# Performance work log

Hardware: AMD Instinct MI355X
Metric: run time of the kernel (lower is better)

The kernel has to match this reference:

```python
"""One inference step (DEPTH=2 layers) of a hybrid causal decoder trunk, run for a prompt group and a sample group that share the same parameters.

Layer (sandwich norm, parallel gated branches):
  h = RMSNorm(x)
  one combined input projection h @ w_in -> [GDN q|k|v|z|beta|alpha, dilated-attn q|k|v (3 groups x 4 heads), pool channels, 3 merge gates]
  A: gated DeltaNet (causal short conv width 4 + SiLU on q/k/v, L2-normed q/k, per-head decay, chunked delta rule, gated RMSNorm output)
  B: dilated sliding-window attention, groups (128,1),(512,4),(2048,16), keys gathered by stride, NoPE; group outputs combined per head slot weighted by their softmax denominators
  C: multi-scale trailing mean pooling (windows 2/4/8/16 on 4 channel groups) minus the token, per-group linear map, per-channel scale
  merged = sum_i sigmoid(gate_i) * (branch_i @ w_br_i);  x = x + RMSNorm(merged @ w_out)
  x = x + RMSNorm(SwiGLU(RMSNorm(x)))

Inputs:
  x_prompt (BATCH, SEQ, D_MODEL); x_sample (DEC_BATCH, DEC_SEQ, D_MODEL)
  cache_win1 (DEPTH, DEC_BATCH, min(128, PAST_LEN), 2, H_G, HD_B)   k/v rows (index 0 = k, 1 = v) of group (128,1)
  cache_win2 (DEPTH, DEC_BATCH, min(512, PAST_LEN), 2, H_G, HD_B)   group (512,4)
  cache_win3 (DEPTH, DEC_BATCH, min(2048, PAST_LEN), 2, H_G, HD_B)  group (2048,16)
  state_gdn  (DEPTH, DEC_BATCH, H_A, DK_A, DV_A)   gated-delta matrix state
  state_conv (DEPTH, DEC_BATCH, CONV_K-1, CONV_CH)  last pre-conv q/k/v rows
  state_pool (DEPTH, DEC_BATCH, POOL_HIST, C_POOL)  last pool-input rows
  weights, each with a leading DEPTH axis.
Returns the tuple
  (y_prompt (BATCH, SEQ, D_MODEL), y_sample (DEC_BATCH, DEC_SEQ, D_MODEL),
   win1_prompt (DEPTH, BATCH, min(128, SEQ), 2, H_G, HD_B), win2_prompt (.., min(512, SEQ), ..), win3_prompt (.., min(2048, SEQ), ..),
   gdn_prompt (DEPTH, BATCH, H_A, DK_A, DV_A), conv_prompt (DEPTH, BATCH, CONV_K-1, CONV_CH), pool_prompt (DEPTH, BATCH, POOL_HIST, C_POOL),
   win1_sample (DEPTH, DEC_BATCH, min(128, PAST_LEN+DEC_SEQ), 2, H_G, HD_B), win2_sample, win3_sample,
   gdn_sample (DEPTH, DEC_BATCH, H_A, DK_A, DV_A), conv_sample (DEPTH, DEC_BATCH, CONV_K-1, CONV_CH), pool_sample (DEPTH, DEC_BATCH, POOL_HIST, C_POOL))
"""
import jax, jax.numpy as jnp
from jax import lax
import numpy as np

D_MODEL = 2048
BATCH = 4
SEQ = 2048
DEPTH = 2
DEC_BATCH = 32
DEC_SEQ = 4
PAST_LEN = 8192

H_A = 8
DK_A = 128
DV_A = 128
QK_A = H_A * DK_A
V_A = H_A * DV_A
CONV_K = 4
CONV_CH = 2 * QK_A + V_A
GDN_CHUNK = 64
DIL_GROUPS = ((128, 1), (512, 4), (2048, 16))
N_GROUPS = len(DIL_GROUPS)
H_G = 4
HD_B = 128
QKV_B = N_GROUPS * H_G * HD_B
OUT_B = H_G * HD_B
Q_BLOCK = 128
POOL_WINDOWS = (2, 4, 8, 16)
C_POOL = 1024
CG = C_POOL // len(POOL_WINDOWS)
POOL_HIST = max(POOL_WINDOWS) - 1
D_FF = ((8 * D_MODEL + 3 * 256 - 1) // (3 * 256)) * 256
EPS = 1e-6
L2_EPS = 1e-6
IN_SPLITS = (QK_A, QK_A, V_A, V_A, H_A, H_A, QKV_B, QKV_B, QKV_B, C_POOL, D_MODEL, D_MODEL, D_MODEL)
N_IN = sum(IN_SPLITS)


def _rms_norm(x, gain):
    xf = x.astype(jnp.float32)
    y = xf * lax.rsqrt(jnp.mean(xf * xf, axis=-1, keepdims=True) + EPS)
    return (y * gain.astype(jnp.float32)).astype(x.dtype)


def _split(x, sizes):
    cuts = [int(c) for c in np.cumsum(sizes)[:-1]]
    return jnp.split(x, cuts, axis=-1)


def _l2norm(x):
    return x * lax.rsqrt(jnp.sum(x * x, axis=-1, keepdims=True) + L2_EPS)


def _causal_conv(hist, u, w):
    T = u.shape[1]
    xp = jnp.concatenate([hist.astype(u.dtype), u], axis=1)
    out = xp[:, 0:T] * w[0]
    for j in range(1, CONV_K):
        out = out + xp[:, j:j + T] * w[j]
    return out, xp[:, -(CONV_K - 1):]


def _gdn_chunked(q, k, v, g, beta, s0, chunk):
    Bn, T, H, DK = q.shape
    DV = v.shape[-1]
    N = T // chunk

    def blocks(t):
        return t.reshape(Bn, N, chunk, H, t.shape[-1]).transpose(1, 0, 3, 2, 4)

    qc, kc, vc = blocks(q), blocks(k), blocks(v)
    gc = jnp.cumsum(g.reshape(Bn, N, chunk, H).transpose(1, 0, 3, 2), axis=-1)
    bc = beta.reshape(Bn, N, chunk, H).transpose(1, 0, 3, 2)
    incl = jnp.tril(jnp.ones((chunk, chunk), dtype=bool))
    strict = jnp.tril(jnp.ones((chunk, chunk), dtype=bool), k=-1)
    diff = gc[..., :, None] - gc[..., None, :]
    decay = jnp.where(incl, jnp.exp(jnp.where(incl, diff, 0.0)), 0.0)
    kb = kc * bc[..., None]
    lower = jnp.where(strict, jnp.einsum('nbhid,nbhjd->nbhij', kb, kc) * decay, 0.0)
    eye = jnp.eye(chunk, dtype=jnp.float32)
    tinv = lax.linalg.triangular_solve(eye + lower, jnp.broadcast_to(eye, lower.shape), left_side=True, lower=True)
    u = tinv @ (vc * bc[..., None])
    w = tinv @ (kb * jnp.exp(gc)[..., None])
    a_intra = jnp.where(incl, jnp.einsum('nbhid,nbhjd->nbhij', qc, kc) * decay, 0.0)

    def step(s, xs):
        qi, ki, ui, wi, gi, ai = xs
        v_new = ui - wi @ s
        o = (qi * jnp.exp(gi)[..., None]) @ s + ai @ v_new
        g_last = gi[..., -1]
        s = s * jnp.exp(g_last)[..., None, None] + jnp.einsum('bhcd,bhce->bhde', ki * jnp.exp(g_last[..., None] - gi)[..., None], v_new)
        return s, o

    s_final, o = lax.scan(step, s0, (qc, kc, u, w, gc, a_intra))
    o = o.transpose(1, 0, 3, 2, 4).reshape(Bn, T, H, DV)
    return o, s_final


def _dilated_group(q, k, v, q_idx, dil, n_back):
    dist = jnp.arange(n_back + 1) * dil
    idx = q_idx[:, None] - dist[None, :]
    valid = idx >= 0
    idx = jnp.maximum(idx, 0)
    kg = k[:, idx].astype(jnp.float32)
    vg = v[:, idx].astype(jnp.float32)
    s = jnp.einsum('bqhd,bqjhd->bqhj', q.astype(jnp.float32), kg) * (HD_B ** -0.5)
    s = jnp.where(valid[None, :, None, :], s, -jnp.inf)
    m = jnp.max(s, axis=-1)
    p = jnp.exp(s - m[..., None])
    return jnp.einsum('bqhj,bqjhd->bqhd', p, vg), m, jnp.sum(p, axis=-1)


def _dilated_mixture(qs, ks, vs, q_idxs):
    parts = [_dilated_group(q, k, v, qi, dil, win // dil)
             for q, k, v, qi, (win, dil) in zip(qs, ks, vs, q_idxs, DIL_GROUPS)]
    m_all = jnp.stack([pt[1] for pt in parts])
    e = jnp.exp(m_all - jnp.max(m_all, axis=0))
    num = sum(e[i][..., None] * parts[i][0] for i in range(N_GROUPS))
    den = sum(e[i] * parts[i][2] for i in range(N_GROUPS))
    return num / den[..., None]


def _dilated_prompt(q, k, v):
    Bn, S = q.shape[:2]
    nb = S // Q_BLOCK
    qb = q.reshape(Bn, nb, Q_BLOCK, N_GROUPS, H_G, HD_B).transpose(1, 0, 2, 3, 4, 5)
    k_g = [k[:, :, gi] for gi in range(N_GROUPS)]
    v_g = [v[:, :, gi] for gi in range(N_GROUPS)]

    def blk(args):
        i, qi = args
        q_idx = i * Q_BLOCK + jnp.arange(Q_BLOCK)
        return _dilated_mixture([qi[:, :, gi] for gi in range(N_GROUPS)], k_g, v_g, [q_idx] * N_GROUPS)

    o = lax.map(blk, (jnp.arange(nb), qb))
    return o.transpose(1, 0, 2, 3, 4).reshape(Bn, S, H_G, HD_B)


def _multiscale_pool(hist, u, pos):
    T = u.shape[1]
    xp = jnp.concatenate([hist.astype(u.dtype), u], axis=1)
    xf = xp.astype(jnp.float32)
    csum = jnp.concatenate([jnp.zeros_like(xf[:, :1]), jnp.cumsum(xf, axis=1)], axis=1)
    end = csum[:, POOL_HIST + 1:POOL_HIST + 1 + T]
    means = []
    for gi, win in enumerate(POOL_WINDOWS):
        ch = slice(gi * CG, (gi + 1) * CG)
        start = csum[:, POOL_HIST + 1 - win:POOL_HIST + 1 - win + T, ch]
        cnt = jnp.minimum(win, pos + 1).astype(jnp.float32)[None, :, None]
        means.append((end[..., ch] - start) / cnt)
    mixed = jnp.concatenate(means, axis=-1) - xf[:, POOL_HIST:]
    return mixed.astype(u.dtype), xp[:, -POOL_HIST:]


def _layer(x, lp, hist, prompt):
    (w_in, conv_w, a_log, dt_bias, gdn_gain, w_pool, pool_scale,
     w_br_a, w_br_b, w_br_c, w_out, w_gu, w_down,
     g_pre_mix, g_post_mix, g_pre_ffn, g_post_ffn) = lp
    conv_hist, s0, pool_hist, win_hists = hist
    Bn, T, _ = x.shape
    dt = x.dtype
    h = _rms_norm(x, g_pre_mix)
    (qa, ka, va, za, ba, aa, qb, kb, vb, uc, ga, gb, gc) = _split(h @ w_in, IN_SPLITS)

    qkv, conv_new = _causal_conv(conv_hist, jnp.concatenate([qa, ka, va], axis=-1), conv_w)
    qkv = jax.nn.silu(qkv).astype(jnp.float32)
    q, k, v = _split(qkv, (QK_A, QK_A, V_A))
    q = _l2norm(q.reshape(Bn, T, H_A, DK_A)) * (DK_A ** -0.5)
    k = _l2norm(k.reshape(Bn, T, H_A, DK_A))
    v = v.reshape(Bn, T, H_A, DV_A)
    beta = jax.nn.sigmoid(ba.astype(jnp.float32))
    g = -jnp.exp(a_log.astype(jnp.float32)) * jax.nn.softplus(aa.astype(jnp.float32) + dt_bias.astype(jnp.float32))
    chunk = GDN_CHUNK if prompt else T
    o, s_new = _gdn_chunked(q, k, v, g, beta, s0.astype(jnp.float32), chunk)
    o = o * lax.rsqrt(jnp.mean(o * o, axis=-1, keepdims=True) + EPS) * gdn_gain.astype(jnp.float32)
    o = o * jax.nn.silu(za.astype(jnp.float32).reshape(Bn, T, H_A, DV_A))
    out_a = o.reshape(Bn, T, V_A).astype(dt)

    qb = qb.reshape(Bn, T, N_GROUPS, H_G, HD_B)
    kb = kb.reshape(Bn, T, N_GROUPS, H_G, HD_B)
    vb = vb.reshape(Bn, T, N_GROUPS, H_G, HD_B)
    kv_new = [jnp.stack([kb[:, :, gi], vb[:, :, gi]], axis=2) for gi in range(N_GROUPS)]
    if prompt:
        ob = _dilated_prompt(qb, kb, vb)
        kv_all = kv_new
    else:
        kv_all = [jnp.concatenate([win_hists[gi].astype(dt), kv_new[gi]], axis=1) for gi in range(N_GROUPS)]
        q_idxs = [kv.shape[1] - T + jnp.arange(T) for kv in kv_all]
        ob = _dilated_mixture([qb[:, :, gi] for gi in range(N_GROUPS)],
                              [kv[:, :, 0] for kv in kv_all], [kv[:, :, 1] for kv in kv_all], q_idxs)
    win_new = [kv_all[gi][:, -win:] for gi, (win, _) in enumerate(DIL_GROUPS)]
    out_b = ob.reshape(Bn, T, OUT_B).astype(dt)

    pos = jnp.arange(T) + (0 if prompt else PAST_LEN)
    pooled, pool_new = _multiscale_pool(pool_hist, uc, pos)
    oc = jnp.einsum('btgc,gcd->btgd', pooled.reshape(Bn, T, len(POOL_WINDOWS), CG), w_pool).reshape(Bn, T, C_POOL) * pool_scale

    merged = (jax.nn.sigmoid(ga) * (out_a @ w_br_a)
              + jax.nn.sigmoid(gb) * (out_b @ w_br_b)
              + jax.nn.sigmoid(gc) * (oc @ w_br_c))
    x = x + _rms_norm(merged @ w_out, g_post_mix)

    gate, up = _split(_rms_norm(x, g_pre_ffn) @ w_gu, (D_FF, D_FF))
    x = x + _rms_norm((jax.nn.silu(gate) * up) @ w_down, g_post_ffn)
    return x, (win_new[0], win_new[1], win_new[2], s_new.astype(dt), conv_new, pool_new)


def setup_inputs(seed: int = 0) -> dict:
    key = jax.random.key(seed)
    ks = jax.random.split(key, 32)
    f32 = jnp.float32

    def nrm(k, shape, s=1.0):
        return jax.random.normal(k, shape, f32) * s

    wb = [min(win, PAST_LEN) for win, _ in DIL_GROUPS]
    return {
        'x_prompt': nrm(ks[0], (BATCH, SEQ, D_MODEL)),
        'x_sample': nrm(ks[1], (DEC_BATCH, DEC_SEQ, D_MODEL)),
        'cache_win1': nrm(ks[2], (DEPTH, DEC_BATCH, wb[0], 2, H_G, HD_B)),
        'cache_win2': nrm(ks[3], (DEPTH, DEC_BATCH, wb[1], 2, H_G, HD_B)),
        'cache_win3': nrm(ks[4], (DEPTH, DEC_BATCH, wb[2], 2, H_G, HD_B)),
        'state_gdn': nrm(ks[5], (DEPTH, DEC_BATCH, H_A, DK_A, DV_A), 0.1),
        'state_conv': nrm(ks[6], (DEPTH, DEC_BATCH, CONV_K - 1, CONV_CH)),
        'state_pool': nrm(ks[7], (DEPTH, DEC_BATCH, POOL_HIST, C_POOL)),
        'w_in': nrm(ks[8], (DEPTH, D_MODEL, N_IN), D_MODEL ** -0.5),
        'conv_w': nrm(ks[9], (DEPTH, CONV_K, CONV_CH), CONV_K ** -0.5),
        'a_log': jnp.log(jax.random.uniform(ks[10], (DEPTH, H_A), f32, 1.0, 16.0)),
        'dt_bias': jnp.log(jnp.expm1(jax.random.uniform(ks[11], (DEPTH, H_A), f32, 1e-3, 0.1))),
        'gdn_gain': 1.0 + nrm(ks[12], (DEPTH, DV_A), 0.02),
        'w_pool': nrm(ks[13], (DEPTH, len(POOL_WINDOWS), CG, CG), CG ** -0.5),
        'pool_scale': 1.0 + nrm(ks[14], (DEPTH, C_POOL), 0.02),
        'w_br_a': nrm(ks[15], (DEPTH, V_A, D_MODEL), V_A ** -0.5),
        'w_br_b': nrm(ks[16], (DEPTH, OUT_B, D_MODEL), OUT_B ** -0.5),
        'w_br_c': nrm(ks[17], (DEPTH, C_POOL, D_MODEL), C_POOL ** -0.5),
        'w_out': nrm(ks[18], (DEPTH, D_MODEL, D_MODEL), D_MODEL ** -0.5),
        'w_gu': nrm(ks[19], (DEPTH, D_MODEL, 2 * D_FF), D_MODEL ** -0.5),
        'w_down': nrm(ks[20], (DEPTH, D_FF, D_MODEL), D_FF ** -0.5),
        'g_pre_mix': 1.0 + nrm(ks[21], (DEPTH, D_MODEL), 0.02),
        'g_post_mix': 1.0 + nrm(ks[22], (DEPTH, D_MODEL), 0.02),
        'g_pre_ffn': 1.0 + nrm(ks[23], (DEPTH, D_MODEL), 0.02),
        'g_post_ffn': 1.0 + nrm(ks[24], (DEPTH, D_MODEL), 0.02),
    }


def reference(x_prompt, x_sample, cache_win1, cache_win2, cache_win3, state_gdn, state_conv, state_pool,
              w_in, conv_w, a_log, dt_bias, gdn_gain, w_pool, pool_scale, w_br_a, w_br_b, w_br_c,
              w_out, w_gu, w_down, g_pre_mix, g_post_mix, g_pre_ffn, g_post_ffn):
    yp, ys = x_prompt, x_sample
    bp = x_prompt.shape[0]
    dt = x_prompt.dtype
    new_p, new_s = [], []
    for l in range(DEPTH):
        lp = (w_in[l], conv_w[l], a_log[l], dt_bias[l], gdn_gain[l], w_pool[l], pool_scale[l],
              w_br_a[l], w_br_b[l], w_br_c[l], w_out[l], w_gu[l], w_down[l],
              g_pre_mix[l], g_post_mix[l], g_pre_ffn[l], g_post_ffn[l])
        hist_p = (jnp.zeros((bp, CONV_K - 1, CONV_CH), dt),
                  jnp.zeros((bp, H_A, DK_A, DV_A), jnp.float32),
                  jnp.zeros((bp, POOL_HIST, C_POOL), dt),
                  None)
        yp, st_p = _layer(yp, lp, hist_p, True)
        hist_s = (state_conv[l], state_gdn[l], state_pool[l], (cache_win1[l], cache_win2[l], cache_win3[l]))
        ys, st_s = _layer(ys, lp, hist_s, False)
        new_p.append(st_p)
        new_s.append(st_s)
    pw1, pw2, pw3, pgdn, pconv, ppool = [jnp.stack([st[i] for st in new_p], axis=0) for i in range(6)]
    sw1, sw2, sw3, sgdn, sconv, spool = [jnp.stack([st[i] for st in new_s], axis=0) for i in range(6)]
    return (yp, ys, pw1, pw2, pw3, pgdn, pconv, ppool, sw1, sw2, sw3, sgdn, sconv, spool)
```

## Files before the change

kernel.hip:

```cpp
#include <hip/hip_runtime.h>
#include <cstdio>
#include <cstdint>

#ifndef MK_ONE_LAUNCH
#define MK_ONE_LAUNCH 1
#endif

#define GAS __attribute__((address_space(1)))
#define CAS __attribute__((address_space(4)))
typedef const float* cfp_t;
#define LAS __attribute__((address_space(3)))
typedef unsigned short bf16;
typedef unsigned v4u __attribute__((ext_vector_type(4)));
typedef unsigned v2u __attribute__((ext_vector_type(2)));
typedef float f32x4 __attribute__((ext_vector_type(4)));
typedef float f32x2 __attribute__((ext_vector_type(2)));
typedef short bf16x8 __attribute__((ext_vector_type(8)));

constexpr int D = 2048, BATCH = 4, SEQ = 2048, DEPTH = 2, DB = 32, DS = 4;
constexpr int MP = BATCH * SEQ;
constexpr int MS = DB * DS;
constexpr int MV = MP + MS;
constexpr int MT = 8448;
constexpr int HA = 8, CONVCH = 3072;
constexpr int CPOOL = 1024, PHIST = 15;
constexpr int DFF = 5632;
constexpr int NIN_SRC = 15888, NIN = 15872;
constexpr int PC_ZA = 3072, PC_QB = 4096, PC_KB = 5632, PC_VB = 7168, PC_UC = 8704, PC_GATE = 9728;
constexpr float EPS = 1e-6f;
constexpr size_t O_YP = 0, O_YS = O_YP + (size_t)MP * D, O_PW1 = O_YS + (size_t)MS * D;
constexpr size_t O_PW2 = O_PW1 + (size_t)2 * 4 * 128 * 1024, O_PW3 = O_PW2 + (size_t)2 * 4 * 512 * 1024, O_PGDN = O_PW3 + (size_t)2 * 4 * 2048 * 1024;
constexpr size_t O_PCONV = O_PGDN + (size_t)2 * 4 * 8 * 16384, O_PPOOL = O_PCONV + (size_t)2 * 4 * 3 * 3072, O_SW1 = O_PPOOL + (size_t)2 * 4 * 15 * 1024;
constexpr size_t O_SW2 = O_SW1 + (size_t)2 * 32 * 128 * 1024, O_SW3 = O_SW2 + (size_t)2 * 32 * 512 * 1024, O_SGDN = O_SW3 + (size_t)2 * 32 * 2048 * 1024;
constexpr size_t O_SCONV = O_SGDN + (size_t)2 * 32 * 8 * 16384, O_SPOOL = O_SCONV + (size_t)2 * 32 * 3 * 3072, O_END = O_SPOOL + (size_t)2 * 32 * 15 * 1024;
static_assert(O_END == 226426880ull, "output size");

constexpr size_t WS_CTL = 0, CTL_BYTES = 1u << 20;
constexpr size_t SZ_WIN = (size_t)NIN * D * 2, SZ_WBRA = (size_t)D * 1024 * 2, SZ_WBRB = (size_t)D * 512 * 2, SZ_WBRC = (size_t)D * 1024 * 2, SZ_WPOOL = (size_t)4 * 256 * 256 * 2;
constexpr size_t SZ_WOUT = (size_t)D * D * 2, SZ_WGU = (size_t)2 * DFF * D * 2, SZ_WDOWN = (size_t)D * DFF * 2;
constexpr size_t WO_IN = 0, WO_BRA = WO_IN + SZ_WIN, WO_BRB = WO_BRA + SZ_WBRA, WO_BRC = WO_BRB + SZ_WBRB, WO_POOL = WO_BRC + SZ_WBRC, WO_OUT = WO_POOL + SZ_WPOOL;
constexpr size_t WO_GU = WO_OUT + SZ_WOUT, WO_DOWN = WO_GU + SZ_WGU, WL_BYTES = WO_DOWN + SZ_WDOWN;
constexpr size_t WS_W = CTL_BYTES;
constexpr size_t WS_H = WS_W + 2 * WL_BYTES;
constexpr size_t WS_PROJ = WS_H + (size_t)MT * D * 2;
constexpr size_t WS_GB = WS_PROJ + (size_t)MT * NIN * 2;
constexpr size_t WS_TOK = WS_GB + (size_t)MT * 16 * 4;
constexpr size_t WS_QN = WS_TOK + (size_t)MT * 8 * 16;
constexpr size_t WS_KN = WS_QN + (size_t)MT * 1024 * 2;
constexpr size_t WS_VV = WS_KN + (size_t)MT * 1024 * 2;
constexpr size_t WS_ORAW = WS_VV + (size_t)MT * 1024 * 2;
constexpr size_t WS_POOLED = WS_ORAW + (size_t)MT * 1024 * 4;
constexpr size_t WS_OUTA = WS_POOLED + (size_t)MT * 1024 * 2;
constexpr size_t WS_OUTB = WS_OUTA + (size_t)MT * 1024 * 2;
constexpr size_t WS_OC = WS_OUTB + (size_t)MT * 512 * 2;
constexpr size_t WS_MERGED = WS_OC + (size_t)MT * 1024 * 2;
constexpr size_t WS_Y = WS_MERGED + (size_t)MT * D * 2;
constexpr size_t WS_X1 = WS_Y + (size_t)MT * D * 2;
constexpr size_t WS_X2 = WS_X1 + (size_t)MT * D * 4;
constexpr size_t WS_ACT = WS_X2 + (size_t)MT * D * 4;
constexpr size_t WS_VT = WS_ACT + (size_t)MT * DFF * 2;
constexpr size_t WS_OBG = WS_VT + (size_t)BATCH * 3 * 4 * 128 * 2048 * 2;
constexpr size_t WS_AST = WS_OBG + (size_t)6 * MV * 512 * 2;
constexpr size_t WS_END = WS_AST + (size_t)6 * MV * 4 * 8;
static_assert(WS_END < 2000000000ull, "workspace");

namespace pg8 {
#define PG8_LAS __attribute__((address_space(3)))
typedef unsigned short bf16_t;
typedef unsigned u32x4 __attribute__((ext_vector_type(4)));
constexpr int BM = 256, BK = 64, HALF = 128, HTB = HALF * BK * 2, STAGE_BYTES = 8 * HTB, NXCD = 8, WGM = 8;
__host__ __device__ __forceinline__ int lds_byte(int r, int c) { const int st = (r >> 4) * 2 + (c >> 5), rr = r & 15, cc = c & 31, ob = rr * 64 + cc * 2; return st * 1024 + (ob ^ (((ob >> 9) & 1) << 5)); }
__host__ __device__ __forceinline__ void stage_rc(int b, int& R, int& C) { const int st = b / 1024, sb = b % 1024, swz = sb ^ (((sb >> 9) & 1) << 5); R = (st >> 1) * 16 + swz / 64; C = (st & 1) * 32 + (swz % 64) / 2; }
__host__ __device__ __forceinline__ int perm32(int rho) { const int n = rho >> 4, i = rho & 15; return 8 * (i >> 2) + 4 * n + (i & 3); }
struct Unit { int pm, pn; };
struct Gemm { const bf16_t* A; const bf16_t* Bt; int lda, ldb, K; int a_pn_step; };
struct StaticOrder {
    int nM, nN, nwg, G, c;
    __host__ __device__ void init(int M, int N, int G_, int c_) { nM = M / BM; nN = N / BM; nwg = nM * nN; G = G_; c = c_; }
    __host__ __device__ bool next(int i, Unit& u) const {
        const long L = (long)i * G + c; if (L >= nwg) return false;
        int wgid = (int)L; { const int q = nwg / NXCD, r = nwg % NXCD, xcd = wgid % NXCD, off = wgid / NXCD; wgid = (xcd < r ? xcd * (q + 1) : r * (q + 1) + (xcd - r) * q) + off; }
        const int nig = WGM * nN, gid = wgid / nig, fm = gid * WGM, gsz = (nM - fm) < WGM ? (nM - fm) : WGM;
        u.pm = fm + ((wgid % nig) % gsz); u.pn = (wgid % nig) / gsz; return true;
    }
    __device__ __forceinline__ void a_ready(const Unit&) const {}
    __device__ __forceinline__ void done(const Unit&) const {}
};
__device__ __forceinline__ unsigned cvt_pk_bf16(float lo, float hi) { unsigned r; asm volatile("v_cvt_pk_bf16_f32 %0, %1, %2" : "=v"(r) : "v"(lo), "v"(hi)); return r; }

template <class Epi, class Sched, bool ALIGN_EPI = true>
__device__ __forceinline__ void gemm_phase(PG8_LAS unsigned char* lds, const Gemm g, const Sched& S, const Epi& E) {
    int tid = threadIdx.x; asm volatile("" : "+v"(tid));
    const int wid = __builtin_amdgcn_readfirstlane(tid >> 6), lane = tid & 63, wr = wid >> 2, wc = wid & 3, fr = lane & 15, fq = lane >> 4;
    int K = g.K; asm volatile("" : "+s"(K));
    const int nt = K / BK;
    unsigned voffA[2], voffB[2];
#pragma unroll
    for (int i = 0; i < 2; ++i) { int R, C; stage_rc(tid * 16 + i * 8192, R, C); const int Rb = ((R & ~31) + perm32(R & 31));
        voffA[i] = (unsigned)(R * g.lda + C) * 2u; voffB[i] = (unsigned)(Rb * g.ldb + C) * 2u; }
    const size_t kstep = (size_t)(BK * 2);
    const size_t hstepA = (size_t)HALF * g.lda * 2, hstepB = (size_t)HALF * g.ldb * 2;
    const size_t tstepA = 2 * hstepA, tstepB = 2 * hstepB;
    const unsigned ldsw = (unsigned)wid * 1024u;
    const int aoff = lds_byte(wr * 64 + fr, fq * 8), boff = lds_byte(wc * 32 + fr, fq * 8);
#define PG8_SA(b, h) (((b) * 2 + (h)) * HTB)
#define PG8_SB(b, h) ((4 + (b) * 2 + (h)) * HTB)
#define PG8_STAGE(bufoff, gbase, voff) do { _Pragma("unroll") for (int _i = 0; _i < 2; ++_i) \
        __builtin_amdgcn_global_load_lds((const unsigned*)((const char*)(gbase) + (voff)[_i]), (PG8_LAS unsigned*)(lds + (bufoff) + ldsw + _i * 8192), 16, 0, 0); } while (0)
#define PG8_LDA(dst, b, h) do { _Pragma("unroll") for (int m = 0; m < 4; ++m) _Pragma("unroll") for (int k = 0; k < 2; ++k) dst[m][k] = *(const PG8_LAS bf16x8*)(lds + PG8_SA(b, h) + aoff + m * 2048 + k * 1024); } while (0)
#define PG8_LDB(dst, b, h) do { _Pragma("unroll") for (int n = 0; n < 2; ++n) _Pragma("unroll") for (int k = 0; k < 2; ++k) dst[n][k] = *(const PG8_LAS bf16x8*)(lds + PG8_SB(b, h) + boff + n * 2048 + k * 1024); } while (0)
#define PG8_MMA(ai, bj, At, Bt) do { __builtin_amdgcn_s_setprio(1); _Pragma("unroll") for (int m = 0; m < 4; ++m) _Pragma("unroll") for (int n = 0; n < 2; ++n) _Pragma("unroll") for (int k = 0; k < 2; ++k) \
        acc[ai][bj][m][n] = __builtin_amdgcn_mfma_f32_16x16x32_bf16(Bt[n][k], At[m][k], acc[ai][bj][m][n], 0, 0, 0); __builtin_amdgcn_s_setprio(0); } while (0)
#define PG8_WAIT_V(n) asm volatile("s_waitcnt vmcnt(" #n ")" ::: "memory")
#define PG8_WAIT_L(n) asm volatile("s_waitcnt lgkmcnt(" #n ")" ::: "memory")
#define PG8_BAR __builtin_amdgcn_s_barrier()
#define PG8_SCHED __builtin_amdgcn_sched_barrier(0)
    Unit cur, nxt; int ui = 0;
    if (!S.next(0, cur)) return;
    f32x4 acc[2][2][4][2];
#pragma unroll
    for (int a = 0; a < 2; ++a)
#pragma unroll
        for (int b = 0; b < 2; ++b)
#pragma unroll
            for (int m = 0; m < 4; ++m)
#pragma unroll
                for (int n = 0; n < 2; ++n) acc[a][b][m][n] = (f32x4){0.f, 0.f, 0.f, 0.f};
    bf16x8 At[4][2], B0[2][2], B1[2][2];
    const char* cA = (const char*)g.A + (size_t)cur.pm * tstepA + (size_t)cur.pn * (size_t)g.a_pn_step; const char* cB = (const char*)g.Bt + (size_t)cur.pn * tstepB;
    S.a_ready(cur);
    PG8_STAGE(PG8_SB(0, 0), cB, voffB); PG8_STAGE(PG8_SB(0, 1), cB + hstepB, voffB); PG8_STAGE(PG8_SA(0, 0), cA, voffA); PG8_STAGE(PG8_SA(0, 1), cA + hstepA, voffA);
    if (wr == 1) PG8_BAR;
    PG8_WAIT_V(2); PG8_BAR;
    PG8_STAGE(PG8_SB(1, 0), cB + kstep, voffB); PG8_STAGE(PG8_SA(1, 0), cA + kstep, voffA); PG8_STAGE(PG8_SB(1, 1), cB + hstepB + kstep, voffB);
    PG8_WAIT_V(6); PG8_BAR;
    for (;;) {
        const bool has_next = S.next(ui + 1, nxt);
        const char* nA = has_next ? (const char*)g.A + (size_t)nxt.pm * tstepA + (size_t)nxt.pn * (size_t)g.a_pn_step : cA; const char* nB = has_next ? (const char*)g.Bt + (size_t)nxt.pn * tstepB : cB;
        for (int t = 0; t < nt; t += 2) {
            const bool last = (t == nt - 2);
            const char* a1 = cA + (size_t)(t + 1) * kstep;
            const char* a2 = last ? nA : cA + (size_t)(t + 2) * kstep; const char* b2 = last ? nB : cB + (size_t)(t + 2) * kstep;
            const char* a3 = a2 + kstep; const char* b3 = b2 + kstep;
            if (last && has_next) S.a_ready(nxt);
            PG8_LDB(B0, 0, 0); PG8_LDB(B1, 0, 1); PG8_SCHED; PG8_LDA(At, 0, 0); PG8_STAGE(PG8_SA(1, 1), a1 + hstepA, voffA);
            PG8_WAIT_V(8); PG8_WAIT_L(0); PG8_BAR; PG8_MMA(0, 0, At, B0); PG8_MMA(0, 1, At, B1); PG8_BAR; PG8_SCHED;
            PG8_LDA(At, 0, 1); PG8_STAGE(PG8_SB(0, 0), b2, voffB); PG8_STAGE(PG8_SB(0, 1), b2 + hstepB, voffB); PG8_STAGE(PG8_SA(0, 0), a2, voffA);
            PG8_WAIT_V(8); PG8_WAIT_L(0); PG8_BAR; PG8_MMA(1, 0, At, B0); PG8_MMA(1, 1, At, B1); PG8_BAR; PG8_SCHED;
            PG8_LDB(B0, 1, 0); PG8_LDB(B1, 1, 1); PG8_SCHED; PG8_LDA(At, 1, 0); PG8_STAGE(PG8_SA(0, 1), a2 + hstepA, voffA);
            PG8_WAIT_V(8); PG8_WAIT_L(0); PG8_BAR; PG8_MMA(0, 0, At, B0); PG8_MMA(0, 1, At, B1); PG8_BAR; PG8_SCHED;
            PG8_LDA(At, 1, 1); PG8_STAGE(PG8_SB(1, 0), b3, voffB); PG8_STAGE(PG8_SB(1, 1), b3 + hstepB, voffB); PG8_STAGE(PG8_SA(1, 0), a3, voffA);
            PG8_WAIT_V(8); PG8_WAIT_L(0); PG8_BAR; PG8_MMA(1, 0, At, B0); PG8_MMA(1, 1, At, B1); PG8_BAR; PG8_SCHED;
        }
        if constexpr (ALIGN_EPI) { if (wr == 0) PG8_BAR; }
        E(acc, cur, wr, wc, fr, fq); S.done(cur);
        if (!has_next) break;
#pragma unroll
        for (int a = 0; a < 2; ++a)
#pragma unroll
            for (int b = 0; b < 2; ++b)
#pragma unroll
                for (int m = 0; m < 4; ++m)
#pragma unroll
                    for (int n = 0; n < 2; ++n) acc[a][b][m][n] = (f32x4){0.f, 0.f, 0.f, 0.f};
        cur = nxt; cA = nA; cB = nB; ++ui;
        if constexpr (ALIGN_EPI) { if (wr == 1) PG8_BAR; }
    }
    PG8_WAIT_V(0);
    if constexpr (!ALIGN_EPI) { if (wr == 0) PG8_BAR; }
    PG8_BAR;
#undef PG8_SA
#undef PG8_SB
#undef PG8_STAGE
#undef PG8_LDA
#undef PG8_LDB
#undef PG8_MMA
#undef PG8_WAIT_V
#undef PG8_WAIT_L
#undef PG8_BAR
#undef PG8_SCHED
}
}

#define LDS_WAIT() asm volatile("s_waitcnt lgkmcnt(0)" ::: "memory")
#define VM_WAIT() asm volatile("s_waitcnt vmcnt(0)" ::: "memory")
__device__ __forceinline__ unsigned f2bf(float f) { unsigned u = __builtin_bit_cast(unsigned, f); return (u + 0x7fffu + ((u >> 16) & 1u)) >> 16; }
typedef __bf16 bf16v2 __attribute__((ext_vector_type(2)));
__device__ __forceinline__ unsigned pk2(float lo, float hi) { const f32x2 v = {lo, hi}; return __builtin_bit_cast(unsigned, __builtin_convertvector(v, bf16v2)); }
__device__ __forceinline__ float bf_lo(unsigned u) { return __builtin_bit_cast(float, u << 16); }
__device__ __forceinline__ float bf_hi(unsigned u) { return __builtin_bit_cast(float, u & 0xffff0000u); }
__device__ __forceinline__ float bf1(bf16 b) { return __builtin_bit_cast(float, ((unsigned)b) << 16); }
__device__ __forceinline__ void unpack8(const v4u u, float (&x)[8]) { x[0] = bf_lo(u.x); x[1] = bf_hi(u.x); x[2] = bf_lo(u.y); x[3] = bf_hi(u.y); x[4] = bf_lo(u.z); x[5] = bf_hi(u.z); x[6] = bf_lo(u.w); x[7] = bf_hi(u.w); }
__device__ __forceinline__ v4u pack8(const float (&x)[8]) { v4u o; o.x = pk2(x[0], x[1]); o.y = pk2(x[2], x[3]); o.z = pk2(x[4], x[5]); o.w = pk2(x[6], x[7]); return o; }
__device__ __forceinline__ float wave_sum(float v) {
#pragma unroll
    for (int o = 1; o < 64; o <<= 1) v += __shfl_xor(v, o);
    return v;
}
__device__ __forceinline__ float wave_max(float v) {
#pragma unroll
    for (int o = 1; o < 64; o <<= 1) v = fmaxf(v, __shfl_xor(v, o));
    return v;
}
__device__ __forceinline__ float sigm(float x) { return 1.f / (1.f + __expf(-x)); }
__device__ __forceinline__ float silu(float x) { return x / (1.f + __expf(-x)); }

#define XB_TMO      128
#define XB_XCNT(j)  (256  + 64 * (j))
#define XB_XSUB(j)  (1280 + 64 * (j))
#define XB_XGEN(j)  (2304 + 64 * (j))
#define XB_TOP      3328
#define XB_TOPGEN   3392
#define XCD_BAR_WORDS 3456
#define XB_SPIN_CAP (1u << 18)
__device__ __forceinline__ unsigned xb_ld(unsigned* p)              { return __hip_atomic_load(p, __ATOMIC_RELAXED, __HIP_MEMORY_SCOPE_AGENT); }
__device__ __forceinline__ unsigned xb_add(unsigned* p, unsigned v) { return __hip_atomic_fetch_add(p, v, __ATOMIC_RELAXED, __HIP_MEMORY_SCOPE_AGENT); }
__device__ __forceinline__ unsigned xb_xcc_id() { return (unsigned)__builtin_amdgcn_s_getreg((3 << 11) | 20) & 0xFu; }
#define XB_SPIN(cond, bar) do { unsigned _sp = 0; while (cond) { __builtin_amdgcn_s_sleep(1); \
    if ((++_sp & 255u) == 0u) { if (xb_ld(&(bar)[XB_TMO])) break; if (_sp > XB_SPIN_CAP) { atomicAdd(&(bar)[XB_TMO], 1u); break; } } } } while (0)
struct XcdBarrier { unsigned* bar; unsigned x; volatile LAS unsigned* st; };
__device__ __forceinline__ XcdBarrier xcd_barrier_post(unsigned* bar, volatile LAS unsigned* st) {
    XcdBarrier b; b.bar = bar; b.x = xb_xcc_id(); b.st = st;
    if (threadIdx.x == 0) (void)xb_add(&bar[XB_XCNT(b.x)], 1u);
    return b;
}
__device__ __forceinline__ void xcd_barrier_complete(unsigned* bar, unsigned x, unsigned& nloc, unsigned& nx) {
    const unsigned G = gridDim.x * gridDim.y * gridDim.z;
    unsigned sum, cnt, mine, sp = 0u;
    for (;;) {
        sum = 0u; cnt = 0u; mine = 0u;
#pragma unroll
        for (unsigned j = 0; j < 16; ++j) { const unsigned c = xb_ld(&bar[XB_XCNT(j)]); sum += c; cnt += (c > 0u) ? 1u : 0u; mine = (j == x) ? c : mine; }
        if (sum == G) break;
        __builtin_amdgcn_s_sleep(1);
        if ((++sp & 255u) == 0u) { if (xb_ld(&bar[XB_TMO])) break; if (sp > XB_SPIN_CAP) { atomicAdd(&bar[XB_TMO], 1u); break; } }
    }
    nloc = mine > 0u ? mine : 1u; nx = cnt > 0u ? cnt : 1u;
}
__device__ __forceinline__ void xcd_barrier(const XcdBarrier& b) {
    asm volatile("s_waitcnt vmcnt(0)" ::: "memory");
    __syncthreads();
    if (threadIdx.x == 0) {
        unsigned* bar = b.bar;
        __builtin_amdgcn_s_waitcnt(0);
        unsigned nloc = b.st[0], nx = b.st[1];
        if (nloc == 0u) { xcd_barrier_complete(bar, b.x, nloc, nx); b.st[0] = nloc; b.st[1] = nx; }
        const unsigned old = xb_add(&bar[XB_XSUB(b.x)], 1u);
        const unsigned gen = old / nloc;
        if (old + 1u == (gen + 1u) * nloc) {
            __builtin_amdgcn_fence(__ATOMIC_RELEASE, "agent");
            asm volatile("s_waitcnt vmcnt(0)" ::: "memory");
            const unsigned og = xb_add(&bar[XB_TOP], 1u);
            const unsigned tg = og / nx;
            if (og + 1u == (tg + 1u) * nx) xb_add(&bar[XB_TOPGEN], 1u);
            else XB_SPIN(xb_ld(&bar[XB_TOPGEN]) == tg, bar);
            __builtin_amdgcn_fence(__ATOMIC_ACQUIRE, "agent");
            xb_add(&bar[XB_XGEN(b.x)], 1u);
            asm volatile("s_waitcnt vmcnt(0)" ::: "memory");
        } else {
            XB_SPIN(xb_ld(&bar[XB_XGEN(b.x)]) == gen, bar);
            __builtin_amdgcn_fence(__ATOMIC_ACQUIRE, "agent");
            asm volatile("s_waitcnt vmcnt(0)" ::: "memory");
        }
    }
    __syncthreads();
}

constexpr int NWAVES = 8;
constexpr int RING_BYTES = 131072, LDSCTL_OFF = RING_BYTES, MISC_OFF = LDSCTL_OFF + 320, LDS_BYTES = 147456;
constexpr int CW_BAR = 4096;

struct Args { const float* in[25]; float* out; unsigned char* ws; int ph_lo, ph_hi; };
struct Frame {
    LAS unsigned char* lds;
    int tid, lane, wave, vcu, G;
    const CAS cfp_t* in; float* out; unsigned char* ws;
};

__device__ __forceinline__ int launder(int x) { asm volatile("" : "+v"(x)); return x; }
template <class T> __device__ __forceinline__ T* launder_p(T* p) { asm volatile("" : "+s"(p)); return p; }
__device__ __forceinline__ const CAS cfp_t* launder_k(const CAS cfp_t* p) { asm volatile("" : "+s"(p)); return p; }
#define RELANE(F0) Frame F = F0; F.lane = launder(F0.lane); F.tid = launder(F0.tid)

struct EpiStore {
    bf16* O; int ldc; int sig_pn;
    __device__ __forceinline__ void operator()(const f32x4 (&acc)[2][2][4][2], const pg8::Unit& u, int wr, int wc, int fr, int fq) const {
        const int row0 = u.pm * 256 + wr * 64 + fr, col0 = u.pn * 256 + wc * 32 + 8 * fq; const bool sg = u.pn >= sig_pn;
#pragma unroll
        for (int ai = 0; ai < 2; ++ai)
#pragma unroll
            for (int m = 0; m < 4; ++m) { bf16* rowp = O + (size_t)(row0 + ai * 128 + m * 16) * ldc + col0;
#pragma unroll
                for (int bj = 0; bj < 2; ++bj) { f32x4 v0 = acc[ai][bj][m][0], v1 = acc[ai][bj][m][1];
                    if (sg) {
#pragma unroll
                        for (int j = 0; j < 4; ++j) { v0[j] = sigm(v0[j]); v1[j] = sigm(v1[j]); } }
                    v4u w; w.x = pg8::cvt_pk_bf16(v0[0], v0[1]); w.y = pg8::cvt_pk_bf16(v0[2], v0[3]); w.z = pg8::cvt_pk_bf16(v1[0], v1[1]); w.w = pg8::cvt_pk_bf16(v1[2], v1[3]);
                    *(v4u*)(rowp + bj * 128) = w; } }
    }
};
template <bool ACCUM> struct EpiMerge {
    bf16* O; const bf16* gate;
    __device__ __forceinline__ void operator()(const f32x4 (&acc)[2][2][4][2], const pg8::Unit& u, int wr, int wc, int fr, int fq) const {
        const int row0 = u.pm * 256 + wr * 64 + fr, col0 = u.pn * 256 + wc * 32 + 8 * fq;
#pragma unroll
        for (int ai = 0; ai < 2; ++ai)
#pragma unroll
            for (int m = 0; m < 4; ++m) { const int row = row0 + ai * 128 + m * 16; bf16* rowp = O + (size_t)row * D + col0; const bf16* gp = gate + (size_t)row * NIN + col0;
#pragma unroll
                for (int bj = 0; bj < 2; ++bj) {
                    float gv[8]; unpack8(*(const v4u*)(gp + bj * 128), gv);
                    float o[8];
#pragma unroll
                    for (int j = 0; j < 4; ++j) { o[j] = acc[ai][bj][m][0][j] * gv[j]; o[4 + j] = acc[ai][bj][m][1][j] * gv[4 + j]; }
                    if (ACCUM) { float p[8]; unpack8(*(const v4u*)(rowp + bj * 128), p);
#pragma unroll
                        for (int j = 0; j < 8; ++j) o[j] += p[j]; }
                    v4u w; w.x = pg8::cvt_pk_bf16(o[0], o[1]); w.y = pg8::cvt_pk_bf16(o[2], o[3]); w.z = pg8::cvt_pk_bf16(o[4], o[5]); w.w = pg8::cvt_pk_bf16(o[6], o[7]);
                    *(v4u*)(rowp + bj * 128) = w; }
                asm volatile("" ::: "memory"); }
    }
};
struct EpiSwiglu {
    bf16* O;
    __device__ __forceinline__ void operator()(const f32x4 (&acc)[2][2][4][2], const pg8::Unit& u, int wr, int wc, int fr, int fq) const {
        const int row0 = u.pm * 256 + wr * 64 + fr, col0 = u.pn * 128 + wc * 32 + 8 * fq;
#pragma unroll
        for (int ai = 0; ai < 2; ++ai)
#pragma unroll
            for (int m = 0; m < 4; ++m) { bf16* rowp = O + (size_t)(row0 + ai * 128 + m * 16) * DFF + col0;
                float o[8];
#pragma unroll
                for (int j = 0; j < 4; ++j) { o[j] = silu(acc[ai][0][m][0][j]) * acc[ai][1][m][0][j]; o[4 + j] = silu(acc[ai][0][m][1][j]) * acc[ai][1][m][1][j]; }
                v4u w; w.x = pg8::cvt_pk_bf16(o[0], o[1]); w.y = pg8::cvt_pk_bf16(o[2], o[3]); w.z = pg8::cvt_pk_bf16(o[4], o[5]); w.w = pg8::cvt_pk_bf16(o[6], o[7]);
                *(v4u*)rowp = w; }
    }
};

__device__ __forceinline__ void transpose_item(const float* W, int ldw, int src_col0, int k0, bf16* WT, int ldt, int dst_row0, LAS float* scr, int lane, const float* rscale = nullptr) {
#pragma unroll 8
    for (int i = 0; i < 32; ++i) { const int kk = 2 * i + (lane >> 5); scr[kk * 33 + (lane & 31)] = W[(size_t)(k0 + kk) * ldw + src_col0 + (lane & 31)]; }
    LDS_WAIT(); asm volatile("" ::: "memory");
    const int c = lane & 7;
#pragma unroll
    for (int j = 0; j < 4; ++j) { const int n = (lane >> 3) + 8 * j; const LAS float* s = scr + (8 * c) * 33 + n; const float m = rscale ? rscale[n] : 1.f;
        v4u o; o.x = pk2(s[0 * 33] * m, s[1 * 33] * m); o.y = pk2(s[2 * 33] * m, s[3 * 33] * m); o.z = pk2(s[4 * 33] * m, s[5 * 33] * m); o.w = pk2(s[6 * 33] * m, s[7 * 33] * m);
        *(v4u*)(WT + (size_t)(dst_row0 + n) * ldt + k0 + 8 * c) = o; }
    LDS_WAIT(); asm volatile("" ::: "memory");
}
constexpr int IT_IN = 32 * 496, IT_BRA = 16 * 64, IT_BRB = 8 * 64, IT_BRC = 16 * 64, IT_POOL = 4 * 4 * 8, IT_OUT = 32 * 64, IT_GU = 32 * 352, IT_DOWN = 88 * 64;
constexpr int IT_LAYER = IT_IN + IT_BRA + IT_BRB + IT_BRC + IT_POOL + IT_OUT + IT_GU + IT_DOWN;
__device__ __forceinline__ void weight_item(Frame& F0, int l, int r, LAS float* scr) {
    RELANE(F0);
    unsigned char* wl = F.ws + WS_W + (size_t)l * WL_BYTES; const int lane = F.lane;
    if (r < IT_IN) { const int kb = r / 496, nb = r % 496, n0 = nb * 32; transpose_item(F.in[8] + (size_t)l * D * NIN_SRC, NIN_SRC, n0 + (n0 >= 4096 ? 16 : 0), kb * 64, (bf16*)(wl + WO_IN), D, n0, scr, lane); return; } r -= IT_IN;
    if (r < IT_BRA) { const int kb = r / 64, nb = r % 64; transpose_item(F.in[15] + (size_t)l * 1024 * D, D, nb * 32, kb * 64, (bf16*)(wl + WO_BRA), 1024, nb * 32, scr, lane); return; } r -= IT_BRA;
    if (r < IT_BRB) { const int kb = r / 64, nb = r % 64; transpose_item(F.in[16] + (size_t)l * 512 * D, D, nb * 32, kb * 64, (bf16*)(wl + WO_BRB), 512, nb * 32, scr, lane); return; } r -= IT_BRB;
    if (r < IT_BRC) { const int kb = r / 64, nb = r % 64; transpose_item(F.in[17] + (size_t)l * 1024 * D, D, nb * 32, kb * 64, (bf16*)(wl + WO_BRC), 1024, nb * 32, scr, lane); return; } r -= IT_BRC;
    if (r < IT_POOL) { const int g = r / 32, kb = (r % 32) / 8, nb = r % 8; transpose_item(F.in[13] + (size_t)(l * 4 + g) * 65536, 256, nb * 32, kb * 64, (bf16*)(wl + WO_POOL) + (size_t)g * 65536, 256, nb * 32, scr, lane, F.in[14] + (size_t)l * CPOOL + g * 256 + nb * 32); return; } r -= IT_POOL;
    if (r < IT_OUT) { const int kb = r / 64, nb = r % 64; transpose_item(F.in[18] + (size_t)l * D * D, D, nb * 32, kb * 64, (bf16*)(wl + WO_OUT), D, nb * 32, scr, lane); return; } r -= IT_OUT;
    if (r < IT_GU) { const int kb = r / 352, nb = r % 352, n0 = nb * 32, pn = n0 >> 8, bj = (n0 >> 7) & 1, rr = n0 & 127;
        transpose_item(F.in[19] + (size_t)l * D * 2 * DFF, 2 * DFF, bj * DFF + 128 * pn + rr, kb * 64, (bf16*)(wl + WO_GU), D, n0, scr, lane); return; } r -= IT_GU;
    { const int kb = r / 64, nb = r % 64; transpose_item(F.in[20] + (size_t)l * DFF * D, D, nb * 32, kb * 64, (bf16*)(wl + WO_DOWN), DFF, nb * 32, scr, lane); }
}

__device__ __forceinline__ void stage_wba(Frame& F0, int l) {
    RELANE(F0);
    LAS float* Wl = (LAS float*)F.lds; const float* w = F.in[8] + (size_t)l * D * NIN_SRC + 4096;
    for (int k = F.tid; k < D; k += NWAVES * 64) { const float* p = w + (size_t)k * NIN_SRC;
        const f32x4 a = *(const f32x4*)p, b = *(const f32x4*)(p + 4), c = *(const f32x4*)(p + 8), d = *(const f32x4*)(p + 12);
        Wl[0 * D + k] = a.x; Wl[1 * D + k] = a.y; Wl[2 * D + k] = a.z; Wl[3 * D + k] = a.w; Wl[4 * D + k] = b.x; Wl[5 * D + k] = b.y; Wl[6 * D + k] = b.z; Wl[7 * D + k] = b.w;
        Wl[8 * D + k] = c.x; Wl[9 * D + k] = c.y; Wl[10 * D + k] = c.z; Wl[11 * D + k] = c.w; Wl[12 * D + k] = d.x; Wl[13 * D + k] = d.y; Wl[14 * D + k] = d.z; Wl[15 * D + k] = d.w; }
    __syncthreads();
}
__device__ __forceinline__ void thin_rows(Frame& F0, const float* xa, const float* xb, const bf16* Y, const float* gpost, float* xout, const float* gpre, bool do_ba, int l_ba) {
    RELANE(F0);
    const int lane = F.lane, gw = F.vcu * NWAVES + F.wave, NGW = F.G * NWAVES;
    bf16* H = (bf16*)(F.ws + WS_H); float* GB = (float*)(F.ws + WS_GB);
    const LAS float* Wl = (const LAS float*)F.lds;
    for (int r = gw; r < MV; r += NGW) {
        const float* xr = (r < MP) ? xa + (size_t)r * D : xb + (size_t)(r - MP) * D;
        f32x4 v[8];
#pragma unroll
        for (int j = 0; j < 8; ++j) v[j] = *(const f32x4*)(xr + 4 * lane + 256 * j);
        if (Y) {
            const bf16* yr = Y + (size_t)r * D; f32x4 y[8]; float ss = 0.f;
#pragma unroll
            for (int j = 0; j < 8; ++j) { const v2u u = *(const v2u*)(yr + 4 * lane + 256 * j); y[j] = (f32x4){bf_lo(u.x), bf_hi(u.x), bf_lo(u.y), bf_hi(u.y)}; ss += (y[j].x * y[j].x + y[j].y * y[j].y) + (y[j].z * y[j].z + y[j].w * y[j].w); }
            const float rstd = rsqrtf(wave_sum(ss) * (1.f / D) + EPS);
#pragma unroll
            for (int j = 0; j < 8; ++j) { const f32x4 g = *(const f32x4*)(gpost + 4 * lane + 256 * j); v[j] = v[j] + y[j] * rstd * g; }
        }
        if (xout) {
#pragma unroll
            for (int j = 0; j < 8; ++j) *(f32x4*)(xout + (size_t)r * D + 4 * lane + 256 * j) = v[j];
        }
        if (gpre) {
            float ss = 0.f;
#pragma unroll
            for (int j = 0; j < 8; ++j) ss += (v[j].x * v[j].x + v[j].y * v[j].y) + (v[j].z * v[j].z + v[j].w * v[j].w);
            const float rstd = rsqrtf(wave_sum(ss) * (1.f / D) + EPS);
#pragma unroll
            for (int j = 0; j < 8; ++j) { const f32x4 g = *(const f32x4*)(gpre + 4 * lane + 256 * j); v[j] = v[j] * rstd * g;
                v2u o; o.x = pk2(v[j].x, v[j].y); o.y = pk2(v[j].z, v[j].w); *(v2u*)(H + (size_t)r * D + 4 * lane + 256 * j) = o; }
            if (do_ba) {
                float mine = 0.f;
#pragma unroll 1
                for (int c = 0; c < 16; ++c) { float p = 0.f;
#pragma unroll
                    for (int j = 0; j < 8; ++j) { const f32x4 w = *(const LAS f32x4*)(Wl + c * D + 256 * j + 4 * lane); p += (v[j].x * w.x + v[j].y * w.y) + (v[j].z * w.z + v[j].w * w.w); }
                    p = wave_sum(p); if (lane == c) mine = p; }
                if (lane < 16) { float o;
                    if (lane < 8) o = sigm(mine);
                    else { const float al = F.in[10][l_ba * HA + lane - 8], dtb = F.in[11][l_ba * HA + lane - 8]; const float z = mine + dtb; const float sp = fmaxf(z, 0.f) + log1pf(__expf(-fabsf(z))); o = -__expf(al) * sp; }
                    GB[(size_t)r * 16 + lane] = o; }
            }
        }
    }
}

__device__ __forceinline__ void prep_rows(Frame& F0, int l) {
    RELANE(F0);
    const int lane = F.lane, gw = F.vcu * NWAVES + F.wave, NGW = F.G * NWAVES;
    const bf16* PROJ = (const bf16*)(F.ws + WS_PROJ); const float* GB = (const float*)(F.ws + WS_GB); f32x4* TOK = (f32x4*)(F.ws + WS_TOK);
    bf16* QN = (bf16*)(F.ws + WS_QN); bf16* KN = (bf16*)(F.ws + WS_KN); bf16* VV = (bf16*)(F.ws + WS_VV); bf16* POOLED = (bf16*)(F.ws + WS_POOLED);
    const float* convw = F.in[9] + (size_t)l * 4 * CONVCH;
    float* out = F.out;
    for (int r = gw; r < MV; r += NGW) {
        const bool samp = r >= MP; const int b = samp ? (r - MP) / DS : r / SEQ, t = samp ? (r - MP) % DS : r % SEQ;
        const bf16* prow = PROJ + (size_t)r * NIN;
        const float* chist = F.in[6] + (size_t)(l * DB + b) * 3 * CONVCH;
        const float* phist = F.in[7] + (size_t)(l * DB + b) * PHIST * CPOOL;
        float qf[2][8], qk[2] = {0.f, 0.f};
#pragma unroll
        for (int j = 0; j < 6; ++j) {
            const int c0 = 512 * j + 8 * lane; float acc[8];
#pragma unroll
            for (int i = 0; i < 8; ++i) acc[i] = 0.f;
#pragma unroll
            for (int tap = 0; tap < 4; ++tap) {
                const int tt = t - 3 + tap; float xv[8];
                if (tt >= 0) unpack8(*(const v4u*)(prow + (ptrdiff_t)(tap - 3) * NIN + c0), xv);
                else if (samp) { const float* hp = chist + (size_t)(tt + 3) * CONVCH + c0; const f32x4 a = *(const f32x4*)hp, bq = *(const f32x4*)(hp + 4); xv[0] = a.x; xv[1] = a.y; xv[2] = a.z; xv[3] = a.w; xv[4] = bq.x; xv[5] = bq.y; xv[6] = bq.z; xv[7] = bq.w; }
                else {
#pragma unroll
                    for (int i = 0; i < 8; ++i) xv[i] = 0.f; }
                const f32x4 w0 = *(const f32x4*)(convw + tap * CONVCH + c0), w1 = *(const f32x4*)(convw + tap * CONVCH + c0 + 4);
                acc[0] += xv[0] * w0.x; acc[1] += xv[1] * w0.y; acc[2] += xv[2] * w0.z; acc[3] += xv[3] * w0.w; acc[4] += xv[4] * w1.x; acc[5] += xv[5] * w1.y; acc[6] += xv[6] * w1.z; acc[7] += xv[7] * w1.w;
            }
            float ss = 0.f;
#pragma unroll
            for (int i = 0; i < 8; ++i) { acc[i] = silu(acc[i]); ss += acc[i] * acc[i]; }
            if (j < 4) {
                ss += __shfl_xor(ss, 1); ss += __shfl_xor(ss, 2); ss += __shfl_xor(ss, 4); ss += __shfl_xor(ss, 8);
                const float sc = rsqrtf(ss + 1e-6f) * (j < 2 ? 0.08838834764831845f : 1.f);
#pragma unroll
                for (int i = 0; i < 8; ++i) acc[i] *= sc;
            }
            if (j < 2) {
#pragma unroll
                for (int i = 0; i < 8; ++i) qf[j][i] = acc[i];
                *(v4u*)(QN + (size_t)r * 1024 + c0) = pack8(acc);
            } else if (j < 4) {
                float p = 0.f;
#pragma unroll
                for (int i = 0; i < 8; ++i) p += qf[j - 2][i] * acc[i];
                p += __shfl_xor(p, 1); p += __shfl_xor(p, 2); p += __shfl_xor(p, 4); p += __shfl_xor(p, 8);
                qk[j - 2] = p;
                *(v4u*)(KN + (size_t)r * 1024 + (c0 - 1024)) = pack8(acc);
            } else *(v4u*)(VV + (size_t)r * 1024 + (c0 - 2048)) = pack8(acc);
        }
        if ((lane & 15) == 0) {
#pragma unroll
            for (int jj = 0; jj < 2; ++jj) { const int hd = 4 * jj + (lane >> 4); const float g = GB[(size_t)r * 16 + 8 + hd], be = GB[(size_t)r * 16 + hd];
                TOK[(size_t)r * 8 + hd] = (f32x4){__expf(g), be, qk[jj], g}; }
        }
#pragma unroll
        for (int j = 0; j < 2; ++j) {
            const int c0 = 512 * j + 8 * lane, gi = c0 >> 8, win = 2 << gi; float sum[8], self[8];
#pragma unroll
            for (int i = 0; i < 8; ++i) { sum[i] = 0.f; self[i] = 0.f; }
            for (int i = 0; i < 16; ++i) {
                if (i < win) {
                    const int tt = t - i; float xv[8];
                    if (tt >= 0) unpack8(*(const v4u*)(prow - (ptrdiff_t)i * NIN + PC_UC + c0), xv);
                    else if (samp) { const float* hp = phist + (size_t)(PHIST + tt) * CPOOL + c0; const f32x4 a = *(const f32x4*)hp, bq = *(const f32x4*)(hp + 4); xv[0] = a.x; xv[1] = a.y; xv[2] = a.z; xv[3] = a.w; xv[4] = bq.x; xv[5] = bq.y; xv[6] = bq.z; xv[7] = bq.w; }
                    else {
#pragma unroll
                        for (int e = 0; e < 8; ++e) xv[e] = 0.f; }
#pragma unroll
                    for (int e = 0; e < 8; ++e) { sum[e] += xv[e]; if (i == 0) self[e] = xv[e]; }
                }
            }
            const float cnt = samp ? (float)win : (float)(win < t + 1 ? win : t + 1); const float inv = 1.f / cnt; float o[8];
#pragma unroll
            for (int e = 0; e < 8; ++e) o[e] = sum[e] * inv - self[e];
            *(v4u*)(POOLED + (size_t)r * 1024 + c0) = pack8(o);
        }
        {
            const int ci = samp ? t - 1 : t - (SEQ - 3);
            if (ci >= 0) { float* dst = out + (samp ? O_SCONV + ((size_t)(l * DB + b) * 3 + ci) * CONVCH : O_PCONV + ((size_t)(l * BATCH + b) * 3 + ci) * CONVCH);
#pragma unroll
                for (int j = 0; j < 6; ++j) { const int c0 = 512 * j + 8 * lane; float xv[8]; unpack8(*(const v4u*)(prow + c0), xv);
                    *(f32x4*)(dst + c0) = (f32x4){xv[0], xv[1], xv[2], xv[3]}; *(f32x4*)(dst + c0 + 4) = (f32x4){xv[4], xv[5], xv[6], xv[7]}; } }
            const int pi = samp ? 11 + t : t - (SEQ - PHIST);
            if (pi >= 0) { float* dst = out + (samp ? O_SPOOL + ((size_t)(l * DB + b) * PHIST + pi) * CPOOL : O_PPOOL + ((size_t)(l * BATCH + b) * PHIST + pi) * CPOOL);
#pragma unroll
                for (int j = 0; j < 2; ++j) { const int c0 = 512 * j + 8 * lane; float xv[8]; unpack8(*(const v4u*)(prow + PC_UC + c0), xv);
                    *(f32x4*)(dst + c0) = (f32x4){xv[0], xv[1], xv[2], xv[3]}; *(f32x4*)(dst + c0 + 4) = (f32x4){xv[4], xv[5], xv[6], xv[7]}; } }
            if (samp && t == 0) {
                float* dst = out + O_SPOOL + (size_t)(l * DB + b) * PHIST * CPOOL; const float* src = phist + 4 * CPOOL;
                for (int i = lane; i < 11 * CPOOL / 4; i += 64) *(f32x4*)(dst + 4 * i) = *(const f32x4*)(src + 4 * i);
            }
#pragma unroll
            for (int gi = 0; gi < 3; ++gi) {
                const int win = 128 << (2 * gi); const int w = samp ? win - DS + t : t - (SEQ - win);
                if (w >= 0) {
                    const size_t obase = samp ? (gi == 0 ? O_SW1 : gi == 1 ? O_SW2 : O_SW3) : (gi == 0 ? O_PW1 : gi == 1 ? O_PW2 : O_PW3);
                    float* dst = out + obase + ((size_t)(l * (samp ? DB : BATCH) + b) * win + w) * 1024;
#pragma unroll
                    for (int kv = 0; kv < 2; ++kv) { float xv[8]; unpack8(*(const v4u*)(prow + (kv ? PC_VB : PC_KB) + gi * 512 + 8 * lane), xv);
                        *(f32x4*)(dst + kv * 512 + 8 * lane) = (f32x4){xv[0], xv[1], xv[2], xv[3]}; *(f32x4*)(dst + kv * 512 + 8 * lane + 4) = (f32x4){xv[4], xv[5], xv[6], xv[7]}; }
                }
            }
        }
    }
}

__device__ __forceinline__ void gdn_scan_item(Frame& F0, int row0, int T, int h, int s, const float* S0, float* Sout) {
    RELANE(F0);
    const int lane = F.lane, dvl = lane & 3, kg = lane >> 2;
    const bf16* QN = (const bf16*)(F.ws + WS_QN); const bf16* KN = (const bf16*)(F.ws + WS_KN); const bf16* VV = (const bf16*)(F.ws + WS_VV);
    const f32x4* TOK = (const f32x4*)(F.ws + WS_TOK); float* ORAW = (float*)(F.ws + WS_ORAW);
    float S[8];
#pragma unroll
    for (int i = 0; i < 8; ++i) S[i] = S0 ? S0[(size_t)(8 * kg + i) * 128 + 4 * s + dvl] : 0.f;
#pragma unroll 2
    for (int t = 0; t < T; ++t) {
        const size_t r = (size_t)(row0 + t);
        float kf[8], qf[8]; unpack8(*(const v4u*)(KN + r * 1024 + h * 128 + 8 * kg), kf); unpack8(*(const v4u*)(QN + r * 1024 + h * 128 + 8 * kg), qf);
        const float v = bf1(VV[r * 1024 + h * 128 + 4 * s + dvl]);
        const f32x4 tk = TOK[r * 8 + h];
        float rk = 0.f, rq = 0.f;
#pragma unroll
        for (int i = 0; i < 8; ++i) { rk += kf[i] * S[i]; rq += qf[i] * S[i]; }
        rk += __shfl_xor(rk, 4); rq += __shfl_xor(rq, 4); rk += __shfl_xor(rk, 8); rq += __shfl_xor(rq, 8);
        rk += __shfl_xor(rk, 16); rq += __shfl_xor(rq, 16); rk += __shfl_xor(rk, 32); rq += __shfl_xor(rq, 32);
        const float a = tk.x, d = tk.y * (v - a * rk), o = a * rq + tk.z * d;
#pragma unroll
        for (int i = 0; i < 8; ++i) S[i] = a * S[i] + kf[i] * d;
        if (kg == 0) ORAW[r * 1024 + h * 128 + 4 * s + dvl] = o;
    }
#pragma unroll
    for (int i = 0; i < 8; ++i) Sout[(size_t)(8 * kg + i) * 128 + 4 * s + dvl] = S[i];
}


template <int CTRL> __device__ __forceinline__ float dpp_f(float x) { return __builtin_bit_cast(float, __builtin_amdgcn_update_dpp(0, __builtin_bit_cast(int, x), CTRL, 0xf, 0xf, true)); }
__device__ __forceinline__ float row16_sum(float x) { x += dpp_f<0xB1>(x); x += dpp_f<0x4E>(x); x += dpp_f<0x124>(x); x += dpp_f<0x128>(x); return x; }
constexpr int SCAN_WAVE_LDS = 2 * 8192 + 512 + 512;
__device__ __forceinline__ void gdn_scan_prompt(Frame& F0, int l, int item) {
    RELANE(F0);
    const int lane = F.lane, kg = lane & 15, dvl = lane >> 4;
    const int s = item & 31, bh = item >> 5, b = bh >> 3, h = bh & 7, row0 = SEQ * b;
    LAS unsigned char* base = F.lds + F.wave * SCAN_WAVE_LDS;
    const bf16* QN = (const bf16*)(F.ws + WS_QN); const bf16* KN = (const bf16*)(F.ws + WS_KN); const bf16* VV = (const bf16*)(F.ws + WS_VV);
    const f32x4* TOK = (const f32x4*)(F.ws + WS_TOK); float* ORAW = (float*)(F.ws + WS_ORAW);
    const bf16* kqsrc = ((lane & 31) < 16 ? KN : QN) + (size_t)(row0 + (lane >> 5)) * 1024 + h * 128 + 8 * (lane & 15);
    const f32x4* toksrc = TOK + (size_t)(row0 + (lane & 15)) * 8 + h;
    const bf16* vsrc = VV + (size_t)(row0 + (lane & 15)) * 1024 + h * 128 + 4 * s;
    float S[8];
#pragma unroll
    for (int i = 0; i < 8; ++i) S[i] = 0.f;
    v4u R[8]; f32x4 Rt = (f32x4){0.f, 0.f, 0.f, 0.f}; v2u Rv = (v2u){0u, 0u};
#define SCAN_LOAD(blk) do { _Pragma("unroll") for (int i = 0; i < 8; ++i) R[i] = *(const v4u*)(kqsrc + (size_t)((blk) * 16 + 2 * i) * 1024); \
        if (lane < 16) { Rt = toksrc[(size_t)(blk) * 16 * 8]; Rv = *(const v2u*)(vsrc + (size_t)(blk) * 16 * 1024); } } while (0)
#define SCAN_WRITE(bufsel) do { _Pragma("unroll") for (int i = 0; i < 8; ++i) *(LAS v4u*)(base + (bufsel) * 8192 + (lane + 64 * i) * 16) = R[i]; \
        if (lane < 16) { *(LAS f32x4*)(base + 16384 + (bufsel) * 256 + lane * 16) = Rt; *(LAS f32x4*)(base + 16896 + (bufsel) * 256 + lane * 16) = (f32x4){bf_lo(Rv.x), bf_hi(Rv.x), bf_lo(Rv.y), bf_hi(Rv.y)}; } } while (0)
    SCAN_LOAD(0); SCAN_WRITE(0);
    constexpr int NBLK = SEQ / 16;
#pragma unroll 1
    for (int blk = 0; blk < NBLK; ++blk) {
        const int cur = blk & 1;
        if (blk + 1 < NBLK) SCAN_LOAD(blk + 1);
        const LAS unsigned char* kb = base + cur * 8192 + kg * 16; const LAS unsigned char* tb = base + 16384 + cur * 256; const LAS unsigned char* vb = base + 16896 + cur * 256 + dvl * 4;
        float osel = 0.f;
#pragma unroll
        for (int j = 0; j < 16; ++j) {
            float kf[8], qf[8]; unpack8(*(const LAS v4u*)(kb + j * 512), kf); unpack8(*(const LAS v4u*)(kb + j * 512 + 256), qf);
            const f32x4 tk = *(const LAS f32x4*)(tb + j * 16); const float v = *(const LAS float*)(vb + j * 16);
            float rk = 0.f, rq = 0.f;
#pragma unroll
            for (int i = 0; i < 8; ++i) { rk += kf[i] * S[i]; rq += qf[i] * S[i]; }
            rk = row16_sum(rk); rq = row16_sum(rq);
            const float a = tk.x, d = tk.y * (v - a * rk), o = a * rq + tk.z * d;
#pragma unroll
            for (int i = 0; i < 8; ++i) S[i] = a * S[i] + kf[i] * d;
            osel = (kg == j) ? o : osel;
        }
        ORAW[(size_t)(row0 + blk * 16 + kg) * 1024 + h * 128 + 4 * s + dvl] = osel;
        if (blk + 1 < NBLK) SCAN_WRITE(cur ^ 1);
    }
#undef SCAN_LOAD
#undef SCAN_WRITE
    float* Sout = F.out + O_PGDN + (size_t)((l * BATCH + b) * HA + h) * 16384;
#pragma unroll
    for (int i = 0; i < 8; ++i) Sout[(size_t)(8 * kg + i) * 128 + 4 * s + dvl] = S[i];
}

constexpr int VT_PITCH = 144, VT_WAVE_LDS = 64 * VT_PITCH, VT_ITEMS = BATCH * 3 * 4 * 2 * 32;
__device__ __forceinline__ void vt_item(Frame& F0, int item) {
    RELANE(F0);
    const int lane = F.lane; LAS unsigned char* T = F.lds + F.wave * VT_WAVE_LDS;
    const int ch = item & 31, dh = (item >> 5) & 1, hh = (item >> 6) & 3, bg = item >> 8, g = bg % 3, b = bg / 3;
    const int dil = 1 << (2 * g), Lc = SEQ >> (2 * g), pos0 = ch * 64, rho = pos0 / Lc, i0 = pos0 % Lc;
    const bf16* PROJ = (const bf16*)(F.ws + WS_PROJ); bf16* VT = (bf16*)(F.ws + WS_VT);
    const bf16* src = PROJ + ((size_t)b * SEQ + (size_t)(i0 + lane) * dil + rho) * NIN + PC_VB + g * 512 + hh * 128 + 64 * dh;
    v4u x[8];
#pragma unroll
    for (int c = 0; c < 8; ++c) x[c] = *(const v4u*)(src + 8 * c);
#pragma unroll
    for (int c = 0; c < 8; ++c) { const unsigned w[4] = {x[c].x, x[c].y, x[c].z, x[c].w};
#pragma unroll
        for (int e = 0; e < 4; ++e) { *(LAS unsigned short*)(T + (8 * c + 2 * e) * VT_PITCH + 2 * lane) = (unsigned short)(w[e] & 0xffffu); *(LAS unsigned short*)(T + (8 * c + 2 * e + 1) * VT_PITCH + 2 * lane) = (unsigned short)(w[e] >> 16); } }
    asm volatile("s_waitcnt lgkmcnt(0)" ::: "memory");
    bf16* dst = VT + ((size_t)((b * 3 + g) * 4 + hh) * 128 + 64 * dh) * 2048 + pos0;
#pragma unroll
    for (int it = 0; it < 8; ++it) { const int p = lane + 64 * it, row = p >> 3, cc = p & 7; const v4u v = *(const LAS v4u*)(T + row * VT_PITCH + 16 * cc); *(v4u*)(dst + (size_t)row * 2048 + 8 * cc) = v; }
    asm volatile("s_waitcnt lgkmcnt(0)" ::: "memory");
}

typedef float f32x16 __attribute__((ext_vector_type(16)));
constexpr int ATT_UNITS = BATCH * 4 * 192;
__device__ __forceinline__ void attn_unit(Frame& F0, int unit) {
    RELANE(F0);
    const int lane = F.lane, r = lane & 31, h = lane >> 5;
    const int bh = unit / 192, b = bh >> 2, hh = bh & 3, u = unit % 192, g = u >> 6, v = u & 63;
    const int dil = 1 << (2 * g), ntpc = 64 >> (2 * g), rho = v / ntpc, i0 = (v % ntpc) * 32, Lc = SEQ >> (2 * g);
    const bf16* PROJ = (const bf16*)(F.ws + WS_PROJ);
    const bf16* cbase = PROJ + ((size_t)b * SEQ + rho) * NIN + g * 512 + hh * 128 + 8 * h;
    const bf16* qp = cbase + (size_t)(i0 + r) * dil * NIN + PC_QB;
    bf16x8 qf[8];
#pragma unroll
    for (int ks = 0; ks < 8; ++ks) qf[ks] = *(const bf16x8*)(qp + 16 * ks);
    f32x16 st[5]; float mx = -1e30f;
#pragma unroll
    for (int kt = 0; kt < 5; ++kt) {
        const int k0 = i0 - 128 + 32 * kt;
#pragma unroll
        for (int i = 0; i < 16; ++i) st[kt][i] = -1e30f;
        if (k0 >= 0) {
            const bf16* kp = cbase + (size_t)(k0 + r) * dil * NIN + PC_KB;
            f32x16 acc;
#pragma unroll
            for (int i = 0; i < 16; ++i) acc[i] = 0.f;
#pragma unroll
            for (int ks = 0; ks < 8; ++ks) acc = __builtin_amdgcn_mfma_f32_32x32x16_bf16(*(const bf16x8*)(kp + 16 * ks), qf[ks], acc, 0, 0, 0);
#pragma unroll
            for (int i = 0; i < 16; ++i) { const int row = (i & 3) + 8 * (i >> 2) + 4 * h; float sv = acc[i];
                if (kt == 0 && row < r) sv = -1e30f;
                if (kt == 4 && row > r) sv = -1e30f;
                st[kt][i] = sv; mx = fmaxf(mx, sv); }
        }
    }
    mx = fmaxf(mx, __shfl_xor(mx, 32));
    const float c = 0.08838834764831845f * 1.4426950408889634f, mc = mx * c; float ls = 0.f;
#pragma unroll
    for (int kt = 0; kt < 5; ++kt)
#pragma unroll
        for (int i = 0; i < 16; ++i) { const float p = __builtin_amdgcn_exp2f(st[kt][i] * c - mc); st[kt][i] = p; ls += p; }
    ls += __shfl_xor(ls, 32);
    f32x16 ot[4];
#pragma unroll
    for (int dt = 0; dt < 4; ++dt)
#pragma unroll
        for (int i = 0; i < 16; ++i) ot[dt][i] = 0.f;
    const bf16* vt = (const bf16*)(F.ws + WS_VT) + ((size_t)((b * 3 + g) * 4 + hh) * 128 + r) * 2048 + rho * Lc + 4 * h;
#pragma unroll
    for (int kt = 0; kt < 5; ++kt) {
        const int k0 = i0 - 128 + 32 * kt;
        if (k0 >= 0) {
#pragma unroll
            for (int sp = 0; sp < 2; ++sp) {
                v4u pu; pu.x = pk2(st[kt][8 * sp + 0], st[kt][8 * sp + 1]); pu.y = pk2(st[kt][8 * sp + 2], st[kt][8 * sp + 3]); pu.z = pk2(st[kt][8 * sp + 4], st[kt][8 * sp + 5]); pu.w = pk2(st[kt][8 * sp + 6], st[kt][8 * sp + 7]);
                const bf16x8 pf = __builtin_bit_cast(bf16x8, pu);
#pragma unroll
                for (int dt = 0; dt < 4; ++dt) {
                    const bf16* vp = vt + (size_t)(32 * dt) * 2048 + k0 + 16 * sp;
                    const v2u lo = *(const v2u*)vp, hi = *(const v2u*)(vp + 8);
                    v4u vu; vu.x = lo.x; vu.y = lo.y; vu.z = hi.x; vu.w = hi.y;
                    ot[dt] = __builtin_amdgcn_mfma_f32_32x32x16_bf16(__builtin_bit_cast(bf16x8, vu), pf, ot[dt], 0, 0, 0);
                }
            }
        }
    }
    const float inv = 1.f / ls; const size_t tok = (size_t)b * SEQ + (size_t)(i0 + r) * dil + rho;
    bf16* op = (bf16*)(F.ws + WS_OBG) + ((size_t)g * MV + tok) * 512 + hh * 128 + 4 * h;
#pragma unroll
    for (int dt = 0; dt < 4; ++dt)
#pragma unroll
        for (int g4 = 0; g4 < 4; ++g4) { v2u w; w.x = pk2(ot[dt][4 * g4] * inv, ot[dt][4 * g4 + 1] * inv); w.y = pk2(ot[dt][4 * g4 + 2] * inv, ot[dt][4 * g4 + 3] * inv); *(v2u*)(op + 32 * dt + 8 * g4) = w; }
    if (h == 0) *(f32x2*)((float*)(F.ws + WS_AST) + (((size_t)g * MV + tok) * 4 + hh) * 2) = (f32x2){mc, ls};
}


__device__ __forceinline__ void attn_sample_item(Frame& F0, int l, int item) {
    RELANE(F0);
    const int lane = F.lane, l16 = lane & 15;
    const int half = item & 1, it2 = item >> 1, g = it2 % 3, bt = it2 / 3, t = bt & 3, b = bt >> 2, dil = 1 << (2 * g), win = 128 * dil, jlo = half ? 65 : 0, part = g + 3 * half;
    const bf16* PROJ = (const bf16*)(F.ws + WS_PROJ);
    const int row = MP + DS * b + t;
    const float* cache = F.in[2 + g] + (size_t)(l * DB + b) * win * 1024 + 8 * lane;
    const bf16* newk = PROJ + (size_t)(MP + DS * b) * NIN + PC_KB + g * 512 + 8 * lane;
    float q[8]; unpack8(*(const v4u*)(PROJ + (size_t)row * NIN + PC_QB + g * 512 + 8 * lane), q);
    const int n_new = (g == 0) ? t + 1 : 1;
    const float c = 0.08838834764831845f * 1.4426950408889634f;
    float sc[5];
#pragma unroll
    for (int jr = 0; jr < 5; ++jr) {
        sc[jr] = -1e30f;
        const int jn = jr < 4 ? 16 : 1;
#pragma unroll 8
        for (int jl = 0; jl < jn; ++jl) {
            const int j = jlo + 16 * jr + jl; float k[8];
            if (j > 128) continue;
            if (j < n_new) unpack8(*(const v4u*)(newk + (size_t)(t - j) * NIN), k);
            else { const float* kp = cache + (size_t)(win + t - j * dil) * 1024; const f32x4 a = *(const f32x4*)kp, bq = *(const f32x4*)(kp + 4); k[0] = a.x; k[1] = a.y; k[2] = a.z; k[3] = a.w; k[4] = bq.x; k[5] = bq.y; k[6] = bq.z; k[7] = bq.w; }
            float sv = (q[0] * k[0] + q[1] * k[1]) + (q[2] * k[2] + q[3] * k[3]) + (q[4] * k[4] + q[5] * k[5]) + (q[6] * k[6] + q[7] * k[7]);
            sv = row16_sum(sv) * c;
            sc[jr] = (l16 == jl) ? sv : sc[jr];
        }
    }
    float mx = -1e30f;
#pragma unroll
    for (int jr = 0; jr < 5; ++jr) mx = fmaxf(mx, sc[jr]);
    mx = fmaxf(mx, dpp_f<0xB1>(mx)); mx = fmaxf(mx, dpp_f<0x4E>(mx)); mx = fmaxf(mx, dpp_f<0x124>(mx)); mx = fmaxf(mx, dpp_f<0x128>(mx));
    float ls = 0.f;
#pragma unroll
    for (int jr = 0; jr < 5; ++jr) { sc[jr] = __builtin_amdgcn_exp2f(sc[jr] - mx); ls += sc[jr]; }
    ls = row16_sum(ls);
    float o[8];
#pragma unroll
    for (int e = 0; e < 8; ++e) o[e] = 0.f;
#pragma unroll
    for (int jr = 0; jr < 5; ++jr) {
        const int jn = jr < 4 ? 16 : 1;
#pragma unroll 8
        for (int jl = 0; jl < jn; ++jl) {
            const int j = jlo + 16 * jr + jl; float vv[8];
            if (j > 128) continue;
            const float p = __shfl(sc[jr], (lane & 48) | jl);
            if (j < n_new) unpack8(*(const v4u*)(newk + (size_t)(t - j) * NIN + (PC_VB - PC_KB)), vv);
            else { const float* vp = cache + (size_t)(win + t - j * dil) * 1024 + 512; const f32x4 a = *(const f32x4*)vp, bq = *(const f32x4*)(vp + 4); vv[0] = a.x; vv[1] = a.y; vv[2] = a.z; vv[3] = a.w; vv[4] = bq.x; vv[5] = bq.y; vv[6] = bq.z; vv[7] = bq.w; }
#pragma unroll
            for (int e = 0; e < 8; ++e) o[e] += p * vv[e];
        }
    }
    const float inv = 1.f / ls;
#pragma unroll
    for (int e = 0; e < 8; ++e) o[e] *= inv;
    *(v4u*)((bf16*)(F.ws + WS_OBG) + ((size_t)part * MV + row) * 512 + 8 * lane) = pack8(o);
    if (l16 == 0) *(f32x2*)((float*)(F.ws + WS_AST) + (((size_t)part * MV + row) * 4 + (lane >> 4)) * 2) = (f32x2){mx, ls};
}

__device__ __forceinline__ void gdn_gate_rows(Frame& F0, int l) {
    RELANE(F0);
    const int lane = F.lane, gw = F.vcu * NWAVES + F.wave, NGW = F.G * NWAVES;
    const float* ORAW = (const float*)(F.ws + WS_ORAW); const bf16* PROJ = (const bf16*)(F.ws + WS_PROJ); bf16* OUTA = (bf16*)(F.ws + WS_OUTA);
    const float* gain = F.in[12] + (size_t)l * 128;
    for (int r = gw; r < MV; r += NGW) {
#pragma unroll
        for (int j = 0; j < 4; ++j) {
            const int c0 = 256 * j + 4 * lane; const f32x4 o = *(const f32x4*)(ORAW + (size_t)r * 1024 + c0);
            float ss = (o.x * o.x + o.y * o.y) + (o.z * o.z + o.w * o.w);
            ss += __shfl_xor(ss, 1); ss += __shfl_xor(ss, 2); ss += __shfl_xor(ss, 4); ss += __shfl_xor(ss, 8); ss += __shfl_xor(ss, 16);
            const float rstd = rsqrtf(ss * (1.f / 128.f) + EPS);
            const f32x4 g = *(const f32x4*)(gain + (c0 & 127)); const v2u zu = *(const v2u*)(PROJ + (size_t)r * NIN + PC_ZA + c0);
            const float z0 = bf_lo(zu.x), z1 = bf_hi(zu.x), z2 = bf_lo(zu.y), z3 = bf_hi(zu.y);
            v2u w; w.x = pk2(o.x * rstd * g.x * silu(z0), o.y * rstd * g.y * silu(z1)); w.y = pk2(o.z * rstd * g.z * silu(z2), o.w * rstd * g.w * silu(z3));
            *(v2u*)(OUTA + (size_t)r * 1024 + c0) = w;
        }
        {
            const int c0 = 8 * lane, hh = lane >> 4; const float* ast = (const float*)(F.ws + WS_AST); const bf16* obg = (const bf16*)(F.ws + WS_OBG);
            const int np = r < MP ? 3 : 6;
            f32x2 sg[6]; float M = -1e30f;
#pragma unroll
            for (int g = 0; g < 6; ++g) { sg[g] = (f32x2){-1e30f, 0.f}; if (g < np) sg[g] = *(const f32x2*)(ast + (((size_t)g * MV + r) * 4 + hh) * 2); M = fmaxf(M, sg[g].x); }
            float wg[6], den = 0.f;
#pragma unroll
            for (int g = 0; g < 6; ++g) { wg[g] = __builtin_amdgcn_exp2f(sg[g].x - M) * sg[g].y; den += wg[g]; }
            const float inv = 1.f / den; float o[8];
#pragma unroll
            for (int e = 0; e < 8; ++e) o[e] = 0.f;
#pragma unroll
            for (int g = 0; g < 6; ++g) if (g < np) { float x[8]; unpack8(*(const v4u*)(obg + ((size_t)g * MV + r) * 512 + c0), x); const float w = wg[g] * inv;
#pragma unroll
                for (int e = 0; e < 8; ++e) o[e] += w * x[e]; }
            *(v4u*)((bf16*)(F.ws + WS_OUTB) + (size_t)r * 512 + c0) = pack8(o);
        }
    }
}


constexpr int CP_PER_B = 31 + 127 + 511, CP_NSUB = DB * CP_PER_B;
__device__ __forceinline__ void side_queue(Frame& F0, int l, volatile LAS unsigned* qctr) {
    RELANE(F0);
    const int lane = F.lane;
    const int cper = (CP_NSUB + F.G - 1) / F.G, c0 = (int)blockIdx.x * cper, ncp = max(0, min(CP_NSUB, c0 + cper) - c0);
    const int wper = (l + 1 < DEPTH) ? (IT_LAYER + F.G - 1) / F.G : 0, w0 = (int)blockIdx.x * wper, nw = max(0, min(IT_LAYER, w0 + wper) - w0);
    LAS float* scr = (LAS float*)(F.lds + (F.wave < 4 ? F.wave * SCAN_WAVE_LDS : 4 * SCAN_WAVE_LDS + (F.wave - 4) * 8448));
    for (;;) {
        unsigned q = 0; if (lane == 0) q = __hip_atomic_fetch_add((LAS unsigned*)qctr, 1u, __ATOMIC_RELAXED, __HIP_MEMORY_SCOPE_WORKGROUP);
        q = (unsigned)__builtin_amdgcn_readfirstlane((int)q);
        if ((int)q >= ncp + nw) break;
        if ((int)q < ncp) {
            const int c = c0 + (int)q, b = c / CP_PER_B, rc = c % CP_PER_B; const int gi = rc < 31 ? 0 : rc < 158 ? 1 : 2, k = rc - (gi == 0 ? 0 : gi == 1 ? 31 : 158), win = 128 << (2 * gi);
            const f32x4* src = (const f32x4*)(F.in[2 + gi] + ((size_t)(l * DB + b) * win + DS + 4 * k) * 1024) + lane;
            f32x4* dst = (f32x4*)(F.out + (gi == 0 ? O_SW1 : gi == 1 ? O_SW2 : O_SW3) + ((size_t)(l * DB + b) * win + 4 * k) * 1024) + lane;
            f32x4 v[16];
#pragma unroll
            for (int i = 0; i < 16; ++i) v[i] = __builtin_nontemporal_load(src + 64 * i);
#pragma unroll
            for (int i = 0; i < 16; ++i) __builtin_nontemporal_store(v[i], dst + 64 * i);
        } else weight_item(F, l + 1, w0 + (int)q - ncp, scr);
    }
}


__device__ __forceinline__ f32x16 skinny_kloop(const bf16* ap, const bf16* bp, int nks, f32x16 acc) {
#pragma unroll 4
    for (int ks = 0; ks < nks; ++ks) acc = __builtin_amdgcn_mfma_f32_32x32x16_bf16(*(const bf16x8*)(ap + 16 * ks), *(const bf16x8*)(bp + 16 * ks), acc, 0, 0, 0);
    return acc;
}
__device__ __forceinline__ f32x2 skinny_reduce(Frame& F, const f32x16& acc) {
    LAS float* P = (LAS float*)F.lds; const int r = F.lane & 31, h = F.lane >> 5;
    __syncthreads();
#pragma unroll
    for (int i = 0; i < 16; ++i) P[(F.wave * 32 + (i & 3) + 8 * (i >> 2) + 4 * h) * 33 + r] = acc[i];
    __syncthreads();
    const int row = F.tid >> 4, col = 2 * (F.tid & 15); f32x2 o = {0.f, 0.f};
#pragma unroll
    for (int w = 0; w < 8; ++w) { o.x += P[(w * 32 + row) * 33 + col]; o.y += P[(w * 32 + row) * 33 + col + 1]; }
    return o;
}
__device__ __forceinline__ void skinny_store(Frame& F0, const bf16* A, int lda, const bf16* Bt, int K, bf16* O) {
    RELANE(F0);
    const int r = F.lane & 31, h = F.lane >> 5, kw = K / 8;
    for (int unit = blockIdx.x; unit < 256; unit += F.G) {
        const int mt = unit >> 6, nt = unit & 63;
        f32x16 acc;
#pragma unroll
        for (int i = 0; i < 16; ++i) acc[i] = 0.f;
        acc = skinny_kloop(A + (size_t)(MP + 32 * mt + r) * lda + F.wave * kw + 8 * h, Bt + (size_t)(32 * nt + r) * K + F.wave * kw + 8 * h, kw / 16, acc);
        const f32x2 o = skinny_reduce(F, acc);
        *(unsigned*)(O + (size_t)(MP + 32 * mt + (F.tid >> 4)) * D + 32 * nt + 2 * (F.tid & 15)) = pk2(o.x, o.y);
    }
}
__device__ __forceinline__ void skinny_merge(Frame& F0, const unsigned char* wl) {
    RELANE(F0);
    const int r = F.lane & 31, h = F.lane >> 5; const bf16* PROJ = (const bf16*)(F.ws + WS_PROJ);
    for (int unit = blockIdx.x; unit < 256; unit += F.G) {
        const int mt = unit >> 6, nt = unit & 63;
        f32x16 tot;
#pragma unroll
        for (int i = 0; i < 16; ++i) tot[i] = 0.f;
#pragma unroll
        for (int br = 0; br < 3; ++br) {
            const int K = br == 1 ? 512 : 1024, kw = K / 8;
            const bf16* A = (const bf16*)(F.ws + (br == 0 ? WS_OUTA : br == 1 ? WS_OUTB : WS_OC)); const bf16* Bt = (const bf16*)(wl + (br == 0 ? WO_BRA : br == 1 ? WO_BRB : WO_BRC));
            f32x16 acc;
#pragma unroll
            for (int i = 0; i < 16; ++i) acc[i] = 0.f;
            acc = skinny_kloop(A + (size_t)(MP + 32 * mt + r) * K + F.wave * kw + 8 * h, Bt + (size_t)(32 * nt + r) * K + F.wave * kw + 8 * h, kw / 16, acc);
            const bf16* gp = PROJ + (size_t)(MP + 32 * mt + 4 * h) * NIN + PC_GATE + br * 2048 + 32 * nt + r;
#pragma unroll
            for (int i = 0; i < 16; ++i) tot[i] += acc[i] * bf1(gp[(size_t)((i & 3) + 8 * (i >> 2)) * NIN]);
        }
        const f32x2 o = skinny_reduce(F, tot);
        *(unsigned*)((bf16*)(F.ws + WS_MERGED) + (size_t)(MP + 32 * mt + (F.tid >> 4)) * D + 32 * nt + 2 * (F.tid & 15)) = pk2(o.x, o.y);
    }
}

constexpr int N_PHASES = 1 + 10 * DEPTH;
__global__ void __launch_bounds__(NWAVES * 64, 2) fwd(Args args) {
    extern __shared__ __attribute__((aligned(16))) unsigned char lds_raw[];
    Frame F;
    F.lds = (LAS unsigned char*)lds_raw;
    F.tid = threadIdx.x; F.lane = F.tid & 63; F.wave = __builtin_amdgcn_readfirstlane(F.tid >> 6);
    F.G = gridDim.x; { const int bx = blockIdx.x; F.vcu = (F.G % 8 == 0) ? (bx % 8) * (F.G / 8) + bx / 8 : bx; }
    const CAS Args* const ap = (const CAS Args*)__builtin_amdgcn_kernarg_segment_ptr();
    F.in = ap->in; F.out = args.out; F.ws = args.ws;
    volatile LAS unsigned* MISC = (volatile LAS unsigned*)(F.lds + MISC_OFF);
    for (int u = F.tid; u < (LDS_BYTES - LDSCTL_OFF) / 4; u += NWAVES * 64) ((LAS unsigned*)(F.lds + LDSCTL_OFF))[u] = 0u;
    __syncthreads();
#if MK_ONE_LAUNCH
    XcdBarrier bar = xcd_barrier_post((unsigned*)(F.ws + WS_CTL) + CW_BAR, MISC + 8);
#define GRID_BAR() xcd_barrier(bar)
#else
#define GRID_BAR() do {} while (0)
#endif
    const int lo = args.ph_lo, hi = args.ph_hi;
#ifndef PHMASK
#define PHMASK 0x7ff
#endif
#define IN(k) (lo <= (k) && (k) < hi)
#define EN(j) ((PHMASK >> (j)) & 1)
#ifndef REPMASK
#define REPMASK 0
#endif
#ifndef SUBREP
#define SUBREP 0
#endif
#define SUBR(j) for (int sr_ = 0; sr_ < 1 + ((SUBREP >> (j)) & 1); ++sr_)
#define REPEAT(j) for (int rep_ = 0; rep_ < 1 + ((REPMASK >> (j)) & 1); ++rep_)
#define REPBAR() do { if (rep_) GRID_BAR(); F.ws = launder_p(args.ws); F.out = launder_p(args.out); F.in = launder_k(ap->in); } while (0)
#define SEAM(k) do { if (IN(k) && IN((k) + 1)) GRID_BAR(); } while (0)
    const int gw = F.vcu * NWAVES + F.wave, NGW = F.G * NWAVES;
    bf16* const H = (bf16*)(F.ws + WS_H); bf16* const PROJ = (bf16*)(F.ws + WS_PROJ);

    if (EN(0) && IN(0)) REPEAT(0) { REPBAR();
        LAS float* scr = (LAS float*)(F.lds + F.wave * 16384);
        for (int it = gw; it < IT_LAYER; it += NGW) weight_item(F, 0, it, scr);
        __syncthreads();
        stage_wba(F, 0);
        thin_rows(F, F.in[0], F.in[1], nullptr, nullptr, nullptr, F.in[21], true, 0);
        __syncthreads();
    }
    SEAM(0);
#pragma unroll 1
    for (int l = 0; l < DEPTH; ++l) {
        const int pb = 1 + 10 * l;
        unsigned char* wl = F.ws + WS_W + (size_t)l * WL_BYTES;
        if (EN(1) && IN(pb + 0)) REPEAT(1) { REPBAR();
            pg8::Gemm g{H, (const bf16*)(wl + WO_IN), D, D, D, 0}; pg8::StaticOrder S; S.init(MT, NIN, F.G, (int)blockIdx.x);
            EpiStore E{PROJ, NIN, PC_GATE / 256};
            pg8::gemm_phase<EpiStore, pg8::StaticOrder>(F.lds, g, S, E);
        }
        SEAM(pb + 0);
        if (EN(2) && IN(pb + 1)) REPEAT(2) { REPBAR(); prep_rows(F, l); for (int it = gw; it < VT_ITEMS; it += NGW) vt_item(F, it); }
        SEAM(pb + 1);
        if (EN(3) && IN(pb + 2)) REPEAT(3) { REPBAR();
            if (F.tid == 0) MISC[16] = 0u;
            { pg8::Gemm g{(const bf16*)(F.ws + WS_POOLED), (const bf16*)(wl + WO_POOL), 1024, 256, 256, 512}; pg8::StaticOrder S; S.init(MT, 1024, F.G, (int)blockIdx.x);
              EpiStore E{(bf16*)(F.ws + WS_OC), 1024, 1 << 30};
              pg8::gemm_phase<EpiStore, pg8::StaticOrder>(F.lds, g, S, E); }
            SUBR(3) for (int it = gw; it < DB * HA * 32; it += NGW) { const int s = it & 31, bh = it >> 5, b = bh >> 3, h = bh & 7;
                gdn_scan_item(F, MP + DS * b, DS, h, s, F.in[5] + (size_t)((l * DB + b) * HA + h) * 16384, F.out + O_SGDN + (size_t)((l * DB + b) * HA + h) * 16384); }
            if (F.wave < 4) {
                SUBR(0) for (int it = F.vcu * 4 + F.wave; it < BATCH * HA * 32; it += F.G * 4) gdn_scan_prompt(F, l, it);
            } else {
                SUBR(1) for (int it = F.vcu * 4 + (F.wave - 4); it < ATT_UNITS; it += F.G * 4) attn_unit(F, it);
                SUBR(2) for (int it = F.vcu * 4 + (F.wave - 4); it < MS * 6; it += F.G * 4) attn_sample_item(F, l, it);
            }
            side_queue(F, l, MISC + 16);
        }
        SEAM(pb + 2);
        if (EN(4) && IN(pb + 3)) REPEAT(4) { REPBAR(); gdn_gate_rows(F, l); }
        SEAM(pb + 3);
        if (EN(5) && IN(pb + 4)) REPEAT(5) { REPBAR();
            pg8::StaticOrder S; S.init(MP, D, F.G, (int)blockIdx.x); bf16* MG = (bf16*)(F.ws + WS_MERGED);
            { pg8::Gemm g{(const bf16*)(F.ws + WS_OUTA), (const bf16*)(wl + WO_BRA), 1024, 1024, 1024, 0}; EpiMerge<false> E{MG, PROJ + PC_GATE}; pg8::gemm_phase<EpiMerge<false>, pg8::StaticOrder>(F.lds, g, S, E); }
            { pg8::Gemm g{(const bf16*)(F.ws + WS_OUTB), (const bf16*)(wl + WO_BRB), 512, 512, 512, 0}; EpiMerge<true> E{MG, PROJ + PC_GATE + 2048}; pg8::gemm_phase<EpiMerge<true>, pg8::StaticOrder>(F.lds, g, S, E); }
            { pg8::Gemm g{(const bf16*)(F.ws + WS_OC), (const bf16*)(wl + WO_BRC), 1024, 1024, 1024, 0}; EpiMerge<true> E{MG, PROJ + PC_GATE + 4096}; pg8::gemm_phase<EpiMerge<true>, pg8::StaticOrder>(F.lds, g, S, E); }
            skinny_merge(F, wl);
        }
        SEAM(pb + 4);
        if (EN(6) && IN(pb + 5)) REPEAT(6) { REPBAR();
            pg8::Gemm g{(const bf16*)(F.ws + WS_MERGED), (const bf16*)(wl + WO_OUT), D, D, D, 0}; pg8::StaticOrder S; S.init(MP, D, F.G, (int)blockIdx.x);
            EpiStore E{(bf16*)(F.ws + WS_Y), D, 1 << 30};
            pg8::gemm_phase<EpiStore, pg8::StaticOrder>(F.lds, g, S, E);
            skinny_store(F, (const bf16*)(F.ws + WS_MERGED), D, (const bf16*)(wl + WO_OUT), D, (bf16*)(F.ws + WS_Y));
        }
        SEAM(pb + 5);
        if (EN(7) && IN(pb + 6)) REPEAT(7) { REPBAR();
            const float* xa = l == 0 ? F.in[0] : (const float*)(F.ws + WS_X2); const float* xb = l == 0 ? F.in[1] : (const float*)(F.ws + WS_X2) + (size_t)MP * D;
            thin_rows(F, xa, xb, (const bf16*)(F.ws + WS_Y), F.in[22] + (size_t)l * D, (float*)(F.ws + WS_X1), F.in[23] + (size_t)l * D, false, 0);
        }
        SEAM(pb + 6);
        if (EN(8) && IN(pb + 7)) REPEAT(8) { REPBAR();
            pg8::Gemm g{H, (const bf16*)(wl + WO_GU), D, D, D, 0}; pg8::StaticOrder S; S.init(MT, 2 * DFF, F.G, (int)blockIdx.x);
            EpiSwiglu E{(bf16*)(F.ws + WS_ACT)};
            pg8::gemm_phase<EpiSwiglu, pg8::StaticOrder>(F.lds, g, S, E);
        }
        SEAM(pb + 7);
        if (EN(9) && IN(pb + 8)) REPEAT(9) { REPBAR();
            pg8::Gemm g{(const bf16*)(F.ws + WS_ACT), (const bf16*)(wl + WO_DOWN), DFF, DFF, DFF, 0}; pg8::StaticOrder S; S.init(MP, D, F.G, (int)blockIdx.x);
            EpiStore E{(bf16*)(F.ws + WS_Y), D, 1 << 30};
            pg8::gemm_phase<EpiStore, pg8::StaticOrder>(F.lds, g, S, E);
            skinny_store(F, (const bf16*)(F.ws + WS_ACT), DFF, (const bf16*)(wl + WO_DOWN), DFF, (bf16*)(F.ws + WS_Y));
        }
        SEAM(pb + 8);
        if (EN(10) && IN(pb + 9)) REPEAT(10) { REPBAR();
            const float* x1 = (const float*)(F.ws + WS_X1);
            if (l + 1 < DEPTH) { stage_wba(F, l + 1);
                thin_rows(F, x1, x1 + (size_t)MP * D, (const bf16*)(F.ws + WS_Y), F.in[24] + (size_t)l * D, (float*)(F.ws + WS_X2), F.in[21] + (size_t)(l + 1) * D, true, l + 1); __syncthreads(); }
            else thin_rows(F, x1, x1 + (size_t)MP * D, (const bf16*)(F.ws + WS_Y), F.in[24] + (size_t)l * D, F.out + O_YP, nullptr, false, 0);
        }
        SEAM(pb + 9);
    }
#undef IN
#undef SEAM
}

extern "C" void kernel_launch(void* const* d_in, const int* in_sizes, int n_in, void* d_out, int out_size, void* d_ws, size_t ws_size, hipStream_t stream) {
    static int grid = 0;
    if (grid == 0) {
        if (n_in != 25 || (size_t)out_size != O_END || ws_size < WS_END) { fprintf(stderr, "kernel_launch: unexpected sizes n_in %d out %d ws %zu\n", n_in, out_size, ws_size); grid = -1; return; }
        int dev = 0, cus = 0, per_cu = 0;
        if (hipGetDevice(&dev) != hipSuccess || hipDeviceGetAttribute(&cus, hipDeviceAttributeMultiprocessorCount, dev) != hipSuccess) { grid = -1; return; }
        if (hipFuncSetAttribute((const void*)fwd, hipFuncAttributeMaxDynamicSharedMemorySize, LDS_BYTES) != hipSuccess) { fprintf(stderr, "kernel_launch: hipFuncSetAttribute failed\n"); grid = -1; return; }
        if (hipOccupancyMaxActiveBlocksPerMultiprocessor(&per_cu, (const void*)fwd, NWAVES * 64, LDS_BYTES) != hipSuccess || per_cu < 1) fprintf(stderr, "kernel_launch: occupancy query says %d\n", per_cu);
        (void)hipGetLastError();
        grid = cus;
    }
    if (grid < 0) return;
    if (hipMemsetAsync((char*)d_ws + WS_CTL, 0, CTL_BYTES, stream) != hipSuccess) return;
    Args a{};
    for (int i = 0; i < 25; ++i) a.in[i] = (const float*)d_in[i];
    a.out = (float*)d_out; a.ws = (unsigned char*)d_ws;
#if MK_ONE_LAUNCH
    a.ph_lo = 0; a.ph_hi = N_PHASES;
    hipLaunchKernelGGL(fwd, dim3(grid), dim3(NWAVES * 64), LDS_BYTES, stream, a);
#else
    for (int p = 0; p < N_PHASES; ++p) { a.ph_lo = p; a.ph_hi = p + 1; hipLaunchKernelGGL(fwd, dim3(grid), dim3(NWAVES * 64), LDS_BYTES, stream, a); }
#endif
}
```

Baseline: 4.199 ms.

## Replace sequential GDN prompt scan with chunked MFMA delta-rule scan

Replaces the per-token recurrent gated-delta scan for the prompt with a chunked (WY-style) formulation. A new phase precomputes per-32-token chunk factors (W, K-decayed, Q, U, intra-chunk attention, decay terms) in parallel using MFMA. A lighter chunk-to-chunk scan then runs on one wave per CU, with DMA double buffering, while the other waves handle attention. Next-layer weight preparation moves into the first phase. This cuts the serial latency of the scan, at the cost of an extra grid-wide phase, more workspace traffic, and bf16 rounding of intermediate state inside the MFMAs.

```diff
diff --git a/kernel.hip b/kernel.hip
--- a/kernel.hip
+++ b/kernel.hip
@@ -16,6 +16,7 @@
 typedef float f32x4 __attribute__((ext_vector_type(4)));
 typedef float f32x2 __attribute__((ext_vector_type(2)));
 typedef short bf16x8 __attribute__((ext_vector_type(8)));
+typedef float f32x16 __attribute__((ext_vector_type(16)));
 
 constexpr int D = 2048, BATCH = 4, SEQ = 2048, DEPTH = 2, DB = 32, DS = 4;
 constexpr int MP = BATCH * SEQ;
@@ -61,7 +62,14 @@
 constexpr size_t WS_VT = WS_ACT + (size_t)MT * DFF * 2;
 constexpr size_t WS_OBG = WS_VT + (size_t)BATCH * 3 * 4 * 128 * 2048 * 2;
 constexpr size_t WS_AST = WS_OBG + (size_t)6 * MV * 512 * 2;
-constexpr size_t WS_END = WS_AST + (size_t)6 * MV * 4 * 8;
+constexpr int GCH = BATCH * HA * (SEQ / 32);
+constexpr size_t WS_WF = WS_AST + (size_t)6 * MV * 4 * 8;
+constexpr size_t WS_KF = WS_WF + (size_t)GCH * 8192;
+constexpr size_t WS_UF = WS_KF + (size_t)GCH * 8192;
+constexpr size_t WS_AF = WS_UF + (size_t)GCH * 16384;
+constexpr size_t WS_TB = WS_AF + (size_t)GCH * 2048;
+constexpr size_t WS_QF = WS_TB + (size_t)GCH * 128;
+constexpr size_t WS_END = WS_QF + (size_t)GCH * 8192;
 static_assert(WS_END < 2000000000ull, "workspace");
 
 namespace pg8 {
@@ -267,7 +275,7 @@
 }
 
 constexpr int NWAVES = 8;
-constexpr int RING_BYTES = 131072, LDSCTL_OFF = RING_BYTES, MISC_OFF = LDSCTL_OFF + 320, LDS_BYTES = 147456;
+constexpr int RING_BYTES = 131072, SCANTV_BYTES = 0, LDSCTL_OFF = RING_BYTES + SCANTV_BYTES, MISC_OFF = LDSCTL_OFF + 320, LDS_BYTES = 147456;
 constexpr int CW_BAR = 4096;
 
 struct Args { const float* in[25]; float* out; unsigned char* ws; int ph_lo, ph_hi; };
@@ -558,54 +566,185 @@
 
 template <int CTRL> __device__ __forceinline__ float dpp_f(float x) { return __builtin_bit_cast(float, __builtin_amdgcn_update_dpp(0, __builtin_bit_cast(int, x), CTRL, 0xf, 0xf, true)); }
 __device__ __forceinline__ float row16_sum(float x) { x += dpp_f<0xB1>(x); x += dpp_f<0x4E>(x); x += dpp_f<0x124>(x); x += dpp_f<0x128>(x); return x; }
-constexpr int SCAN_WAVE_LDS = 2 * 8192 + 512 + 512;
-__device__ __forceinline__ void gdn_scan_prompt(Frame& F0, int l, int item) {
-    RELANE(F0);
-    const int lane = F.lane, kg = lane & 15, dvl = lane >> 4;
-    const int s = item & 31, bh = item >> 5, b = bh >> 3, h = bh & 7, row0 = SEQ * b;
-    LAS unsigned char* base = F.lds + F.wave * SCAN_WAVE_LDS;
-    const bf16* QN = (const bf16*)(F.ws + WS_QN); const bf16* KN = (const bf16*)(F.ws + WS_KN); const bf16* VV = (const bf16*)(F.ws + WS_VV);
-    const f32x4* TOK = (const f32x4*)(F.ws + WS_TOK); float* ORAW = (float*)(F.ws + WS_ORAW);
-    const bf16* kqsrc = ((lane & 31) < 16 ? KN : QN) + (size_t)(row0 + (lane >> 5)) * 1024 + h * 128 + 8 * (lane & 15);
-    const f32x4* toksrc = TOK + (size_t)(row0 + (lane & 15)) * 8 + h;
-    const bf16* vsrc = VV + (size_t)(row0 + (lane & 15)) * 1024 + h * 128 + 4 * s;
-    float S[8];
-#pragma unroll
-    for (int i = 0; i < 8; ++i) S[i] = 0.f;
-    v4u R[8]; f32x4 Rt = (f32x4){0.f, 0.f, 0.f, 0.f}; v2u Rv = (v2u){0u, 0u};
-#define SCAN_LOAD(blk) do { _Pragma("unroll") for (int i = 0; i < 8; ++i) R[i] = *(const v4u*)(kqsrc + (size_t)((blk) * 16 + 2 * i) * 1024); \
-        if (lane < 16) { Rt = toksrc[(size_t)(blk) * 16 * 8]; Rv = *(const v2u*)(vsrc + (size_t)(blk) * 16 * 1024); } } while (0)
-#define SCAN_WRITE(bufsel) do { _Pragma("unroll") for (int i = 0; i < 8; ++i) *(LAS v4u*)(base + (bufsel) * 8192 + (lane + 64 * i) * 16) = R[i]; \
-        if (lane < 16) { *(LAS f32x4*)(base + 16384 + (bufsel) * 256 + lane * 16) = Rt; *(LAS f32x4*)(base + 16896 + (bufsel) * 256 + lane * 16) = (f32x4){bf_lo(Rv.x), bf_hi(Rv.x), bf_lo(Rv.y), bf_hi(Rv.y)}; } } while (0)
-    SCAN_LOAD(0); SCAN_WRITE(0);
-    constexpr int NBLK = SEQ / 16;
+
+__device__ __forceinline__ bf16x8 pack_acc(const f32x16& x, int sp) {
+    v4u p; p.x = pk2(x[8 * sp + 0], x[8 * sp + 1]); p.y = pk2(x[8 * sp + 2], x[8 * sp + 3]); p.z = pk2(x[8 * sp + 4], x[8 * sp + 5]); p.w = pk2(x[8 * sp + 6], x[8 * sp + 7]);
+    return __builtin_bit_cast(bf16x8, p);
+}
+constexpr int GA_PITCH = 272, GA_LT_PITCH = 36, GA_WAVE_LDS = 32 * GA_PITCH + 32 * GA_LT_PITCH * 4 + 384;
+__device__ __forceinline__ void gdn_ga_item(Frame& F0, int ch) {
+    RELANE(F0);
+    const int lane = F.lane, r = lane & 31, h = lane >> 5;
+    const int c = ch & 63, bh = ch >> 6, hd = bh & 7, b = bh >> 3, row0 = b * SEQ + 32 * c;
+    LAS unsigned char* TL = F.lds + F.wave * GA_WAVE_LDS; LAS float* LT = (LAS float*)(TL + 32 * GA_PITCH); LAS float* GS = (LAS float*)(TL + 32 * GA_PITCH + 32 * GA_LT_PITCH * 4);
+    const bf16* QN = (const bf16*)(F.ws + WS_QN); const bf16* KN = (const bf16*)(F.ws + WS_KN); const bf16* VV = (const bf16*)(F.ws + WS_VV); const f32x4* TOK = (const f32x4*)(F.ws + WS_TOK);
+    { const f32x4 tk = TOK[(size_t)(row0 + r) * 8 + hd]; if (h == 0) { GS[r] = tk.w; GS[32 + r] = tk.y; } }
+#pragma unroll
+    for (int i = 0; i < 8; ++i) { const int p = lane + 64 * i, rw = p >> 4, c16 = p & 15; *(LAS v4u*)(TL + rw * GA_PITCH + 16 * c16) = *(const v4u*)(KN + (size_t)(row0 + rw) * 1024 + hd * 128 + 8 * c16); }
+    asm volatile("s_waitcnt lgkmcnt(0)" ::: "memory");
+    float gcv[32], bev[32];
+#pragma unroll
+    for (int i = 0; i < 8; ++i) { const f32x4 a = *(const LAS f32x4*)(GS + 4 * i), bq = *(const LAS f32x4*)(GS + 32 + 4 * i);
+        gcv[4 * i] = a.x; gcv[4 * i + 1] = a.y; gcv[4 * i + 2] = a.z; gcv[4 * i + 3] = a.w; bev[4 * i] = bq.x; bev[4 * i + 1] = bq.y; bev[4 * i + 2] = bq.z; bev[4 * i + 3] = bq.w; }
+#pragma unroll
+    for (int i = 1; i < 32; ++i) gcv[i] += gcv[i - 1];
+    if (lane == 0) {
+#pragma unroll
+        for (int i = 0; i < 8; ++i) *(LAS f32x4*)(GS + 64 + 4 * i) = (f32x4){gcv[4 * i], gcv[4 * i + 1], gcv[4 * i + 2], gcv[4 * i + 3]}; }
+    asm volatile("s_waitcnt lgkmcnt(0)" ::: "memory");
+    const float gc_own = GS[64 + r], fr = (float)r;
+    const bf16* kp = KN + (size_t)(row0 + r) * 1024 + hd * 128 + 8 * h; const bf16* qp = QN + (size_t)(row0 + r) * 1024 + hd * 128 + 8 * h;
+    f32x16 akk, aqk;
+#pragma unroll
+    for (int i = 0; i < 16; ++i) { akk[i] = 0.f; aqk[i] = 0.f; }
+#pragma unroll
+    for (int ks = 0; ks < 8; ++ks) { const bf16x8 kf = *(const bf16x8*)(kp + 16 * ks), qf = *(const bf16x8*)(qp + 16 * ks);
+        akk = __builtin_amdgcn_mfma_f32_32x32x16_bf16(kf, kf, akk, 0, 0, 0); aqk = __builtin_amdgcn_mfma_f32_32x32x16_bf16(kf, qf, aqk, 0, 0, 0); }
+#pragma unroll
+    for (int g4 = 0; g4 < 4; ++g4) { f32x4 w;
+#pragma unroll
+        for (int e = 0; e < 4; ++e) { const int k0 = 8 * g4 + e, k1 = k0 + 4; const float gk = h ? gcv[k1] : gcv[k0], bk = h ? bev[k1] : bev[k0]; const int kk = h ? k1 : k0;
+            const float lo = fminf(fmaxf((float)kk - fr, 0.f), 1.f);
+            w[e] = lo * bk * akk[4 * g4 + e] * __expf(fminf(gk - gc_own, 0.f));
+            aqk[4 * g4 + e] = (1.f - lo) * aqk[4 * g4 + e] * __expf(fminf(gc_own - gk, 0.f)); }
+        *(LAS f32x4*)(LT + r * GA_LT_PITCH + 8 * g4 + 4 * h) = w; }
+    bf16x8* AF = (bf16x8*)(F.ws + WS_AF) + (size_t)ch * 128;
+    AF[lane] = pack_acc(aqk, 0); AF[64 + lane] = pack_acc(aqk, 1);
+    asm volatile("s_waitcnt lgkmcnt(0)" ::: "memory");
+    float t[32];
+#pragma unroll
+    for (int j = 31; j >= 0; --j) {
+        float acc = 1.f - fminf(fabsf(fr - (float)j), 1.f);
+#pragma unroll
+        for (int gq = (j + 1) >> 2; gq < 8; ++gq) { const f32x4 lv = *(const LAS f32x4*)(LT + j * GA_LT_PITCH + 4 * gq);
+#pragma unroll
+            for (int e = 0; e < 4; ++e) if (4 * gq + e > j) acc -= t[4 * gq + e] * lv[e]; }
+        t[j] = acc;
+    }
+    bf16x8 t1f[2], t2f[2];
+#pragma unroll
+    for (int sp = 0; sp < 2; ++sp) { float x1[8], x2[8];
+#pragma unroll
+        for (int e = 0; e < 8; ++e) { const int j0 = 16 * sp + e, j1 = j0 + 8; const float tv = h ? t[j1] : t[j0], bj = h ? bev[j1] : bev[j0], gj = h ? gcv[j1] : gcv[j0]; x1[e] = tv * bj; x2[e] = x1[e] * __expf(gj); }
+        t1f[sp] = __builtin_bit_cast(bf16x8, pack8(x1)); t2f[sp] = __builtin_bit_cast(bf16x8, pack8(x2)); }
+    { bf16x8* QFo = (bf16x8*)(F.ws + WS_QF) + (size_t)ch * 512; const bf16* qrow = QN + (size_t)(row0 + r) * 1024 + hd * 128 + 4 * h;
+#pragma unroll
+      for (int tl = 0; tl < 4; ++tl)
+#pragma unroll
+          for (int sp = 0; sp < 2; ++sp) { const v2u qlo = *(const v2u*)(qrow + 32 * tl + 16 * sp), qhi = *(const v2u*)(qrow + 32 * tl + 16 * sp + 8); v4u qu; qu.x = qlo.x; qu.y = qlo.y; qu.z = qhi.x; qu.w = qhi.y; QFo[(tl * 2 + sp) * 64 + lane] = __builtin_bit_cast(bf16x8, qu); } }
+    const float g_last = gcv[31];
+    bf16x8* WF = (bf16x8*)(F.ws + WS_WF) + (size_t)ch * 512; bf16x8* KF = (bf16x8*)(F.ws + WS_KF) + (size_t)ch * 512;
+#pragma unroll
+    for (int tl = 0; tl < 4; ++tl) {
+        f32x16 acc;
+#pragma unroll
+        for (int i = 0; i < 16; ++i) acc[i] = 0.f;
+        const LAS unsigned char* col = TL + (32 * tl + r) * 2;
+#pragma unroll
+        for (int sp = 0; sp < 2; ++sp) { unsigned w[4];
+#pragma unroll
+            for (int e = 0; e < 4; ++e) { const unsigned lo = *(const LAS unsigned short*)(col + (16 * sp + 8 * h + 2 * e) * GA_PITCH), hi = *(const LAS unsigned short*)(col + (16 * sp + 8 * h + 2 * e + 1) * GA_PITCH); w[e] = lo | (hi << 16); }
+            v4u wu; wu.x = w[0]; wu.y = w[1]; wu.z = w[2]; wu.w = w[3];
+            acc = __builtin_amdgcn_mfma_f32_32x32x16_bf16(__builtin_bit_cast(bf16x8, wu), t2f[sp], acc, 0, 0, 0); }
+#pragma unroll
+        for (int i = 0; i < 16; ++i) acc[i] = -acc[i];
+#pragma unroll
+        for (int sp = 0; sp < 2; ++sp) { WF[(tl * 2 + sp) * 64 + lane] = pack_acc(acc, sp);
+            float x[8];
+#pragma unroll
+            for (int e = 0; e < 8; ++e) { const int j0 = 16 * sp + 8 * (e >> 2) + (e & 3), j1 = j0 + 4; const float gj = h ? gcv[j1] : gcv[j0];
+                const unsigned kv = *(const LAS unsigned short*)(col + (j0 + 4 * h) * GA_PITCH); x[e] = __builtin_bit_cast(float, kv << 16) * __expf(g_last - gj); }
+            KF[(tl * 2 + sp) * 64 + lane] = __builtin_bit_cast(bf16x8, pack8(x)); }
+    }
+    asm volatile("s_waitcnt lgkmcnt(0)" ::: "memory");
+#pragma unroll
+    for (int i = 0; i < 8; ++i) { const int p = lane + 64 * i, rw = p >> 4, c16 = p & 15; *(LAS v4u*)(TL + rw * GA_PITCH + 16 * c16) = *(const v4u*)(VV + (size_t)(row0 + rw) * 1024 + hd * 128 + 8 * c16); }
+    asm volatile("s_waitcnt lgkmcnt(0)" ::: "memory");
+    f32x4* UF = (f32x4*)(F.ws + WS_UF) + (size_t)ch * 1024;
+#pragma unroll
+    for (int tl = 0; tl < 4; ++tl) {
+        f32x16 acc;
+#pragma unroll
+        for (int i = 0; i < 16; ++i) acc[i] = 0.f;
+        const LAS unsigned char* col = TL + (32 * tl + r) * 2;
+#pragma unroll
+        for (int sp = 0; sp < 2; ++sp) { unsigned w[4];
+#pragma unroll
+            for (int e = 0; e < 4; ++e) { const unsigned lo = *(const LAS unsigned short*)(col + (16 * sp + 8 * h + 2 * e) * GA_PITCH), hi = *(const LAS unsigned short*)(col + (16 * sp + 8 * h + 2 * e + 1) * GA_PITCH); w[e] = lo | (hi << 16); }
+            v4u wu; wu.x = w[0]; wu.y = w[1]; wu.z = w[2]; wu.w = w[3];
+            acc = __builtin_amdgcn_mfma_f32_32x32x16_bf16(t1f[sp], __builtin_bit_cast(bf16x8, wu), acc, 0, 0, 0); }
+#pragma unroll
+        for (int g4 = 0; g4 < 4; ++g4) UF[(tl * 4 + g4) * 64 + lane] = (f32x4){acc[4 * g4], acc[4 * g4 + 1], acc[4 * g4 + 2], acc[4 * g4 + 3]};
+    }
+    if (h == 0) ((float*)(F.ws + WS_TB))[(size_t)ch * 32 + r] = __expf(gc_own);
+    asm volatile("s_waitcnt lgkmcnt(0)" ::: "memory");
+}
+
+constexpr int GSC_ITEMS = BATCH * HA * 4;
+constexpr int GSB_WF = 0, GSB_KF = 8192, GSB_QF = 16384, GSB_UF = 24576, GSB_AF = 28672, GSB_TB = 30720, GSB_AL = 34816, GSB_STRIDE = 36864;
+__device__ __forceinline__ void gdn_chunk_scan(Frame& F0, int l, int item) {
+    RELANE(F0);
+    const int lane = F.lane, r = lane & 31, h = lane >> 5;
+    const int sl = item & 3, bh = item >> 2, hd = bh & 7, b = bh >> 3;
+    float* ORAW = (float*)(F.ws + WS_ORAW);
+    LAS unsigned char* buf = F.lds;
+#define GS_DMA(src, off) __builtin_amdgcn_global_load_lds((const unsigned*)(src), (LAS unsigned*)(bp + (off)), 16, 0, 0)
+#define GS_FETCH(cc, bsel) do { const size_t ch_ = (size_t)bh * 64 + (cc); LAS unsigned char* bp = buf + (bsel) * GSB_STRIDE; \
+        const bf16x8* wf_ = (const bf16x8*)(F.ws + WS_WF) + ch_ * 512 + lane; const bf16x8* kf_ = (const bf16x8*)(F.ws + WS_KF) + ch_ * 512 + lane; const bf16x8* qf_ = (const bf16x8*)(F.ws + WS_QF) + ch_ * 512 + lane; \
+        const f32x4* uf_ = (const f32x4*)(F.ws + WS_UF) + ch_ * 1024 + (size_t)sl * 256 + lane; const bf16x8* af_ = (const bf16x8*)(F.ws + WS_AF) + ch_ * 128 + lane; const float* tb_ = (const float*)(F.ws + WS_TB) + ch_ * 32; \
+        _Pragma("unroll") for (int i_ = 0; i_ < 8; ++i_) { GS_DMA(wf_ + i_ * 64, GSB_WF + i_ * 1024); GS_DMA(qf_ + i_ * 64, GSB_QF + i_ * 1024); } \
+        _Pragma("unroll") for (int i_ = 0; i_ < 4; ++i_) { GS_DMA(uf_ + i_ * 64, GSB_UF + i_ * 1024); GS_DMA(tb_ + 8 * i_ + 4 * h, GSB_TB + i_ * 1024); } \
+        GS_DMA(af_, GSB_AF); GS_DMA(af_ + 64, GSB_AF + 1024); GS_DMA(tb_ + 28, GSB_AL); \
+        _Pragma("unroll") for (int i_ = 0; i_ < 8; ++i_) GS_DMA(kf_ + i_ * 64, GSB_KF + i_ * 1024); } while (0)
+    f32x16 S[4];
+#pragma unroll
+    for (int tl = 0; tl < 4; ++tl)
+#pragma unroll
+        for (int i = 0; i < 16; ++i) S[tl][i] = 0.f;
+    GS_FETCH(0, 0);
 #pragma unroll 1
-    for (int blk = 0; blk < NBLK; ++blk) {
-        const int cur = blk & 1;
-        if (blk + 1 < NBLK) SCAN_LOAD(blk + 1);
-        const LAS unsigned char* kb = base + cur * 8192 + kg * 16; const LAS unsigned char* tb = base + 16384 + cur * 256; const LAS unsigned char* vb = base + 16896 + cur * 256 + dvl * 4;
-        float osel = 0.f;
-#pragma unroll
-        for (int j = 0; j < 16; ++j) {
-            float kf[8], qf[8]; unpack8(*(const LAS v4u*)(kb + j * 512), kf); unpack8(*(const LAS v4u*)(kb + j * 512 + 256), qf);
-            const f32x4 tk = *(const LAS f32x4*)(tb + j * 16); const float v = *(const LAS float*)(vb + j * 16);
-            float rk = 0.f, rq = 0.f;
-#pragma unroll
-            for (int i = 0; i < 8; ++i) { rk += kf[i] * S[i]; rq += qf[i] * S[i]; }
-            rk = row16_sum(rk); rq = row16_sum(rq);
-            const float a = tk.x, d = tk.y * (v - a * rk), o = a * rq + tk.z * d;
-#pragma unroll
-            for (int i = 0; i < 8; ++i) S[i] = a * S[i] + kf[i] * d;
-            osel = (kg == j) ? o : osel;
-        }
-        ORAW[(size_t)(row0 + blk * 16 + kg) * 1024 + h * 128 + 4 * s + dvl] = osel;
-        if (blk + 1 < NBLK) SCAN_WRITE(cur ^ 1);
-    }
-#undef SCAN_LOAD
-#undef SCAN_WRITE
-    float* Sout = F.out + O_PGDN + (size_t)((l * BATCH + b) * HA + h) * 16384;
-#pragma unroll
-    for (int i = 0; i < 8; ++i) Sout[(size_t)(8 * kg + i) * 128 + 4 * s + dvl] = S[i];
+    for (int c = 0; c < SEQ / 32; ++c) {
+        const int row0 = b * SEQ + 32 * c;
+        asm volatile("s_waitcnt vmcnt(0)" ::: "memory");
+        if (c + 1 < SEQ / 32) GS_FETCH(c + 1, (c + 1) & 1);
+        const LAS unsigned char* bp = buf + (c & 1) * GSB_STRIDE + lane * 16;
+        f32x16 P, O1;
+#pragma unroll
+        for (int g4 = 0; g4 < 4; ++g4) { const f32x4 u = *(const LAS f32x4*)(bp + GSB_UF + g4 * 1024); P[4 * g4] = u.x; P[4 * g4 + 1] = u.y; P[4 * g4 + 2] = u.z; P[4 * g4 + 3] = u.w; }
+#pragma unroll
+        for (int i = 0; i < 16; ++i) O1[i] = 0.f;
+#pragma unroll
+        for (int tl = 0; tl < 4; ++tl)
+#pragma unroll
+            for (int sp = 0; sp < 2; ++sp) {
+                const bf16x8 sf = pack_acc(S[tl], sp);
+                P = __builtin_amdgcn_mfma_f32_32x32x16_bf16(*(const LAS bf16x8*)(bp + GSB_WF + (tl * 2 + sp) * 1024), sf, P, 0, 0, 0);
+                O1 = __builtin_amdgcn_mfma_f32_32x32x16_bf16(*(const LAS bf16x8*)(bp + GSB_QF + (tl * 2 + sp) * 1024), sf, O1, 0, 0, 0);
+            }
+#pragma unroll
+        for (int g4 = 0; g4 < 4; ++g4) { const f32x4 eg = *(const LAS f32x4*)(bp + GSB_TB + g4 * 1024); O1[4 * g4] *= eg.x; O1[4 * g4 + 1] *= eg.y; O1[4 * g4 + 2] *= eg.z; O1[4 * g4 + 3] *= eg.w; }
+        const bf16x8 vf0 = pack_acc(P, 0), vf1 = pack_acc(P, 1);
+        O1 = __builtin_amdgcn_mfma_f32_32x32x16_bf16(*(const LAS bf16x8*)(bp + GSB_AF), vf0, O1, 0, 0, 0);
+        O1 = __builtin_amdgcn_mfma_f32_32x32x16_bf16(*(const LAS bf16x8*)(bp + GSB_AF + 1024), vf1, O1, 0, 0, 0);
+        const float a_last = (*(const LAS f32x4*)(bp + GSB_AL)).w;
+#pragma unroll
+        for (int tl = 0; tl < 4; ++tl) {
+#pragma unroll
+            for (int i = 0; i < 16; ++i) S[tl][i] *= a_last;
+            S[tl] = __builtin_amdgcn_mfma_f32_32x32x16_bf16(*(const LAS bf16x8*)(bp + GSB_KF + (tl * 2) * 1024), vf0, S[tl], 0, 0, 0);
+            S[tl] = __builtin_amdgcn_mfma_f32_32x32x16_bf16(*(const LAS bf16x8*)(bp + GSB_KF + (tl * 2 + 1) * 1024), vf1, S[tl], 0, 0, 0);
+        }
+        float* op = ORAW + (size_t)(row0 + 4 * h) * 1024 + hd * 128 + 32 * sl + r;
+#pragma unroll
+        for (int i = 0; i < 16; ++i) op[(size_t)((i & 3) + 8 * (i >> 2)) * 1024] = O1[i];
+    }
+#undef GS_DMA
+#undef GS_FETCH
+    float* Sout = F.out + O_PGDN + (size_t)((l * BATCH + b) * HA + hd) * 16384 + 32 * sl + r;
+#pragma unroll
+    for (int tl = 0; tl < 4; ++tl)
+#pragma unroll
+        for (int i = 0; i < 16; ++i) Sout[(size_t)(32 * tl + (i & 3) + 8 * (i >> 2) + 4 * h) * 128] = S[tl][i];
 }
 
 constexpr int VT_PITCH = 144, VT_WAVE_LDS = 64 * VT_PITCH, VT_ITEMS = BATCH * 3 * 4 * 2 * 32;
@@ -630,7 +769,6 @@
     asm volatile("s_waitcnt lgkmcnt(0)" ::: "memory");
 }
 
-typedef float f32x16 __attribute__((ext_vector_type(16)));
 constexpr int ATT_UNITS = BATCH * 4 * 192;
 __device__ __forceinline__ void attn_unit(Frame& F0, int unit) {
     RELANE(F0);
@@ -807,8 +945,8 @@
     RELANE(F0);
     const int lane = F.lane;
     const int cper = (CP_NSUB + F.G - 1) / F.G, c0 = (int)blockIdx.x * cper, ncp = max(0, min(CP_NSUB, c0 + cper) - c0);
-    const int wper = (l + 1 < DEPTH) ? (IT_LAYER + F.G - 1) / F.G : 0, w0 = (int)blockIdx.x * wper, nw = max(0, min(IT_LAYER, w0 + wper) - w0);
-    LAS float* scr = (LAS float*)(F.lds + (F.wave < 4 ? F.wave * SCAN_WAVE_LDS : 4 * SCAN_WAVE_LDS + (F.wave - 4) * 8448));
+    const int wper = 0,     w0 = (int)blockIdx.x * wper, nw = max(0, min(IT_LAYER, w0 + wper) - w0);
+    LAS float* scr = (LAS float*)F.lds;
     for (;;) {
         unsigned q = 0; if (lane == 0) q = __hip_atomic_fetch_add((LAS unsigned*)qctr, 1u, __ATOMIC_RELAXED, __HIP_MEMORY_SCOPE_WORKGROUP);
         q = (unsigned)__builtin_amdgcn_readfirstlane((int)q);
@@ -881,7 +1019,7 @@
     }
 }
 
-constexpr int N_PHASES = 1 + 10 * DEPTH;
+constexpr int N_PHASES = 1 + 11 * DEPTH;
 __global__ void __launch_bounds__(NWAVES * 64, 2) fwd(Args args) {
     extern __shared__ __attribute__((aligned(16))) unsigned char lds_raw[];
     Frame F;
@@ -901,7 +1039,7 @@
 #endif
     const int lo = args.ph_lo, hi = args.ph_hi;
 #ifndef PHMASK
-#define PHMASK 0x7ff
+#define PHMASK 0xfff
 #endif
 #define IN(k) (lo <= (k) && (k) < hi)
 #define EN(j) ((PHMASK >> (j)) & 1)
@@ -920,7 +1058,7 @@
 
     if (EN(0) && IN(0)) REPEAT(0) { REPBAR();
         LAS float* scr = (LAS float*)(F.lds + F.wave * 16384);
-        for (int it = gw; it < IT_LAYER; it += NGW) weight_item(F, 0, it, scr);
+        for (int it = gw; it < 2 * IT_LAYER; it += NGW) { const int l = it >= IT_LAYER ? 1 : 0; weight_item(F, l, it - l * IT_LAYER, scr); }
         __syncthreads();
         stage_wba(F, 0);
         thin_rows(F, F.in[0], F.in[1], nullptr, nullptr, nullptr, F.in[21], true, 0);
@@ -929,7 +1067,7 @@
     SEAM(0);
 #pragma unroll 1
     for (int l = 0; l < DEPTH; ++l) {
-        const int pb = 1 + 10 * l;
+        const int pb = 1 + 11 * l;
         unsigned char* wl = F.ws + WS_W + (size_t)l * WL_BYTES;
         if (EN(1) && IN(pb + 0)) REPEAT(1) { REPBAR();
             pg8::Gemm g{H, (const bf16*)(wl + WO_IN), D, D, D, 0}; pg8::StaticOrder S; S.init(MT, NIN, F.G, (int)blockIdx.x);
@@ -939,64 +1077,69 @@
         SEAM(pb + 0);
         if (EN(2) && IN(pb + 1)) REPEAT(2) { REPBAR(); prep_rows(F, l); for (int it = gw; it < VT_ITEMS; it += NGW) vt_item(F, it); }
         SEAM(pb + 1);
-        if (EN(3) && IN(pb + 2)) REPEAT(3) { REPBAR();
+        if (EN(3) && IN(pb + 2)) REPEAT(3) { REPBAR(); for (int it = gw; it < GCH; it += NGW) gdn_ga_item(F, it); }
+        SEAM(pb + 2);
+        if (EN(4) && IN(pb + 3)) REPEAT(4) { REPBAR();
             if (F.tid == 0) MISC[16] = 0u;
             { pg8::Gemm g{(const bf16*)(F.ws + WS_POOLED), (const bf16*)(wl + WO_POOL), 1024, 256, 256, 512}; pg8::StaticOrder S; S.init(MT, 1024, F.G, (int)blockIdx.x);
               EpiStore E{(bf16*)(F.ws + WS_OC), 1024, 1 << 30};
               pg8::gemm_phase<EpiStore, pg8::StaticOrder>(F.lds, g, S, E); }
             SUBR(3) for (int it = gw; it < DB * HA * 32; it += NGW) { const int s = it & 31, bh = it >> 5, b = bh >> 3, h = bh & 7;
                 gdn_scan_item(F, MP + DS * b, DS, h, s, F.in[5] + (size_t)((l * DB + b) * HA + h) * 16384, F.out + O_SGDN + (size_t)((l * DB + b) * HA + h) * 16384); }
-            if (F.wave < 4) {
-                SUBR(0) for (int it = F.vcu * 4 + F.wave; it < BATCH * HA * 32; it += F.G * 4) gdn_scan_prompt(F, l, it);
-            } else {
-                SUBR(1) for (int it = F.vcu * 4 + (F.wave - 4); it < ATT_UNITS; it += F.G * 4) attn_unit(F, it);
-                SUBR(2) for (int it = F.vcu * 4 + (F.wave - 4); it < MS * 6; it += F.G * 4) attn_sample_item(F, l, it);
+            {
+                const bool scanw = (F.wave == 0) && (F.vcu < GSC_ITEMS);
+                if (scanw) { SUBR(0) gdn_chunk_scan(F, l, F.vcu); }
+                else {
+                    const int aw = F.vcu < GSC_ITEMS ? F.vcu * 7 + F.wave - 1 : GSC_ITEMS * 7 + (F.vcu - GSC_ITEMS) * 8 + F.wave, naw = F.G * 8 - GSC_ITEMS;
+                    SUBR(1) for (int it = aw; it < ATT_UNITS; it += naw) attn_unit(F, it);
+                    SUBR(2) for (int it = aw; it < MS * 6; it += naw) attn_sample_item(F, l, it);
+                }
             }
             side_queue(F, l, MISC + 16);
         }
-        SEAM(pb + 2);
-        if (EN(4) && IN(pb + 3)) REPEAT(4) { REPBAR(); gdn_gate_rows(F, l); }
         SEAM(pb + 3);
-        if (EN(5) && IN(pb + 4)) REPEAT(5) { REPBAR();
+        if (EN(5) && IN(pb + 4)) REPEAT(5) { REPBAR(); gdn_gate_rows(F, l); }
+        SEAM(pb + 4);
+        if (EN(6) && IN(pb + 5)) REPEAT(6) { REPBAR();
             pg8::StaticOrder S; S.init(MP, D, F.G, (int)blockIdx.x); bf16* MG = (bf16*)(F.ws + WS_MERGED);
             { pg8::Gemm g{(const bf16*)(F.ws + WS_OUTA), (const bf16*)(wl + WO_BRA), 1024, 1024, 1024, 0}; EpiMerge<false> E{MG, PROJ + PC_GATE}; pg8::gemm_phase<EpiMerge<false>, pg8::StaticOrder>(F.lds, g, S, E); }
             { pg8::Gemm g{(const bf16*)(F.ws + WS_OUTB), (const bf16*)(wl + WO_BRB), 512, 512, 512, 0}; EpiMerge<true> E{MG, PROJ + PC_GATE + 2048}; pg8::gemm_phase<EpiMerge<true>, pg8::StaticOrder>(F.lds, g, S, E); }
             { pg8::Gemm g{(const bf16*)(F.ws + WS_OC), (const bf16*)(wl + WO_BRC), 1024, 1024, 1024, 0}; EpiMerge<true> E{MG, PROJ + PC_GATE + 4096}; pg8::gemm_phase<EpiMerge<true>, pg8::StaticOrder>(F.lds, g, S, E); }
             skinny_merge(F, wl);
         }
-        SEAM(pb + 4);
-        if (EN(6) && IN(pb + 5)) REPEAT(6) { REPBAR();
+        SEAM(pb + 5);
+        if (EN(7) && IN(pb + 6)) REPEAT(7) { REPBAR();
             pg8::Gemm g{(const bf16*)(F.ws + WS_MERGED), (const bf16*)(wl + WO_OUT), D, D, D, 0}; pg8::StaticOrder S; S.init(MP, D, F.G, (int)blockIdx.x);
             EpiStore E{(bf16*)(F.ws + WS_Y), D, 1 << 30};
             pg8::gemm_phase<EpiStore, pg8::StaticOrder>(F.lds, g, S, E);
             skinny_store(F, (const bf16*)(F.ws + WS_MERGED), D, (const bf16*)(wl + WO_OUT), D, (bf16*)(F.ws + WS_Y));
         }
-        SEAM(pb + 5);
-        if (EN(7) && IN(pb + 6)) REPEAT(7) { REPBAR();
+        SEAM(pb + 6);
+        if (EN(8) && IN(pb + 7)) REPEAT(8) { REPBAR();
             const float* xa = l == 0 ? F.in[0] : (const float*)(F.ws + WS_X2); const float* xb = l == 0 ? F.in[1] : (const float*)(F.ws + WS_X2) + (size_t)MP * D;
             thin_rows(F, xa, xb, (const bf16*)(F.ws + WS_Y), F.in[22] + (size_t)l * D, (float*)(F.ws + WS_X1), F.in[23] + (size_t)l * D, false, 0);
         }
-        SEAM(pb + 6);
-        if (EN(8) && IN(pb + 7)) REPEAT(8) { REPBAR();
+        SEAM(pb + 7);
+        if (EN(9) && IN(pb + 8)) REPEAT(9) { REPBAR();
             pg8::Gemm g{H, (const bf16*)(wl + WO_GU), D, D, D, 0}; pg8::StaticOrder S; S.init(MT, 2 * DFF, F.G, (int)blockIdx.x);
             EpiSwiglu E{(bf16*)(F.ws + WS_ACT)};
             pg8::gemm_phase<EpiSwiglu, pg8::StaticOrder>(F.lds, g, S, E);
         }
-        SEAM(pb + 7);
-        if (EN(9) && IN(pb + 8)) REPEAT(9) { REPBAR();
+        SEAM(pb + 8);
+        if (EN(10) && IN(pb + 9)) REPEAT(10) { REPBAR();
             pg8::Gemm g{(const bf16*)(F.ws + WS_ACT), (const bf16*)(wl + WO_DOWN), DFF, DFF, DFF, 0}; pg8::StaticOrder S; S.init(MP, D, F.G, (int)blockIdx.x);
             EpiStore E{(bf16*)(F.ws + WS_Y), D, 1 << 30};
             pg8::gemm_phase<EpiStore, pg8::StaticOrder>(F.lds, g, S, E);
             skinny_store(F, (const bf16*)(F.ws + WS_ACT), DFF, (const bf16*)(wl + WO_DOWN), DFF, (bf16*)(F.ws + WS_Y));
         }
-        SEAM(pb + 8);
-        if (EN(10) && IN(pb + 9)) REPEAT(10) { REPBAR();
+        SEAM(pb + 9);
+        if (EN(11) && IN(pb + 10)) REPEAT(11) { REPBAR();
             const float* x1 = (const float*)(F.ws + WS_X1);
             if (l + 1 < DEPTH) { stage_wba(F, l + 1);
                 thin_rows(F, x1, x1 + (size_t)MP * D, (const bf16*)(F.ws + WS_Y), F.in[24] + (size_t)l * D, (float*)(F.ws + WS_X2), F.in[21] + (size_t)(l + 1) * D, true, l + 1); __syncthreads(); }
             else thin_rows(F, x1, x1 + (size_t)MP * D, (const bf16*)(F.ws + WS_Y), F.in[24] + (size_t)l * D, F.out + O_YP, nullptr, false, 0);
         }
-        SEAM(pb + 9);
+        SEAM(pb + 10);
     }
 #undef IN
 #undef SEAM
```

Result: faster. 3.903 ms (-7.0%).
